# Optimization experiments

Measured on AMD Instinct MI355X. Metric: run time of the kernel, lower is better.

## Reference

```python
"""Hybrid parallel-head-group backbone for a diffusion / flow-matching generator over latent tokens.

Two post-norm (DeepNorm) layers. Each layer has a token-mixing sub-layer and a channel-mixing
sub-layer, both adaLN-modulated by c (latent tokens) or by the learned constant c_ctx (context
tokens). The token-mixing sub-layer uses one combined input projection whose output columns are
split among four parallel head groups: (A) bidirectional S5 diagonal complex SSM + GLU,
(B) chunked gMLP spatial gating, (C) multi-scale centred pooling mixer, (D) bidirectional Mamba-2
SSD. The four outputs are concatenated and passed through one output projection. The
channel mixer is a gated MLP with a depthwise 3x3 convolution over the latent grid
(1-D width-3 over the context sequence). Context tokens form an un-noised prefix sharing all
weights; only the recurrent state of A and D carries from context to latent.

Inputs:  x (BATCH, SEQ, D_MODEL), c (BATCH, D_MODEL), ctx (BATCH, CTX_LEN, D_MODEL), c_ctx (D_MODEL,)
         plus per-layer parameters stacked along a leading DEPTH axis.
Output:  latent stream (BATCH, SEQ, D_MODEL).
"""
import math
import jax, jax.numpy as jnp
from jax import lax

D_MODEL = 2048
BATCH = 2
SEQ = 4096
DEPTH = 2

CTX_LEN = 256
GRID_W = 64
MIX_WIDTH = D_MODEL
N_MIXERS = 4
GROUP_W = MIX_WIDTH // N_MIXERS
S5_CH = 16
S5_GROUPS = GROUP_W // S5_CH
S5_STATE = 64
S5_DT_MIN = 1e-3
S5_DT_MAX = 1e-1
SG_HEADS = 4
SG_HEAD_DIM = GROUP_W // SG_HEADS
SG_CHUNK = 128
POOL_WINDOWS = (2, 4, 8, 16)
POOL_DIM = GROUP_W // len(POOL_WINDOWS)
M2_HEAD_DIM = 64
M2_HEADS = GROUP_W // M2_HEAD_DIM
M2_STATE = 128
M2_GROUPS = 2
M2_CONV = 4
M2_PAD = (M2_CONV // 2, M2_CONV - 1 - M2_CONV // 2)
M2_CHUNK = 128
M2_XBC = GROUP_W + 2 * M2_GROUPS * M2_STATE
M2_DT_MIN = 1e-3
M2_DT_MAX = 1e-1
IN_SIZES = (GROUP_W, GROUP_W, GROUP_W, GROUP_W, GROUP_W, M2_XBC, 2 * M2_HEADS)
IN_WIDTH = 5 * GROUP_W + M2_XBC + 2 * M2_HEADS
FFN_HIDDEN = ((8 * D_MODEL // 3 + 255) // 256) * 256
FFN_CONV = 3
DEEPNORM_ALPHA = (2 * DEPTH) ** 0.25
DEEPNORM_BETA = (8 * DEPTH) ** -0.25
LN_EPS = 1e-5
RMS_EPS = 1e-5


def layer_norm(x, g, b):
    xf = x.astype(jnp.float32)
    mu = jnp.mean(xf, -1, keepdims=True)
    var = jnp.mean(jnp.square(xf - mu), -1, keepdims=True)
    return ((xf - mu) * lax.rsqrt(var + LN_EPS) * g + b).astype(x.dtype)


def modulate(x, shift, scale):
    return x * (1 + scale) + shift


def split_in(p):
    offs, o = [], 0
    for s in IN_SIZES[:-1]:
        o += s
        offs.append(o)
    return jnp.split(p, offs, axis=-1)


def dw_conv1d(x, w, b, pad):
    y = lax.conv_general_dilated(x, w[:, None, :].astype(x.dtype), window_strides=(1,), padding=[pad],
                                 dimension_numbers=('NWC', 'WIO', 'NWC'), feature_group_count=x.shape[-1])
    return y + b.astype(x.dtype)


def _lin_combine(e1, e2):
    a1, b1 = e1
    a2, b2 = e2
    return a2 * a1, a2 * b1 + b2


def s5_states(u, a_bar, b_bar, h0, reverse):
    bu = jnp.einsum('blgh,gph->blgp', u.astype(jnp.complex64), b_bar)
    a = jnp.broadcast_to(a_bar, (1, u.shape[1]) + a_bar.shape)
    a_cum, h = lax.associative_scan(_lin_combine, (a, bu), reverse=reverse, axis=1)
    return h + a_cum * h0[:, None]


def s5_mixer(u_ctx, u_lat, a_re, a_im, b_re, b_im, c_re, c_im, log_step, d, glu_w, glu_b, need_ctx):
    f32 = jnp.float32

    def groups(u):
        return u.astype(f32).reshape(u.shape[0], u.shape[1], S5_GROUPS, S5_CH)

    uc, ul = groups(u_ctx), groups(u_lat)
    ys_ctx, ys_lat = [], []
    for direction, reverse in enumerate((False, True)):
        lam = lax.complex(a_re[direction].astype(f32), a_im[direction].astype(f32))
        step = jnp.exp(log_step[direction].astype(f32))[:, None]
        a_bar = jnp.exp(lam * step)
        b_bar = ((a_bar - 1.0) / lam)[..., None] * lax.complex(b_re[direction].astype(f32),
                                                               b_im[direction].astype(f32))
        c_mat = lax.complex(c_re[direction].astype(f32), c_im[direction].astype(f32))
        h0 = jnp.zeros((uc.shape[0], S5_GROUPS, S5_STATE), jnp.complex64)
        hc = s5_states(uc, a_bar, b_bar, h0, reverse)
        hc_final = hc[:, 0] if reverse else hc[:, -1]
        hl = s5_states(ul, a_bar, b_bar, hc_final, reverse)
        ys_lat.append(jnp.einsum('blgp,ghp->blgh', hl, c_mat).real)
        if need_ctx:
            ys_ctx.append(jnp.einsum('blgp,ghp->blgh', hc, c_mat).real)

    def finish(ys, u, u_orig):
        y = (ys[0] + ys[1] + d.astype(f32).reshape(S5_GROUPS, S5_CH) * u).reshape(u_orig.shape)
        z = jax.nn.gelu(y)
        return (z * jax.nn.sigmoid(z @ glu_w.astype(f32) + glu_b.astype(f32))).astype(u_orig.dtype)

    y_lat = finish(ys_lat, ul, u_lat)
    y_ctx = finish(ys_ctx, uc, u_ctx) if need_ctx else None
    return y_ctx, y_lat


def chunk_gating(u, v, ln_g, ln_b, w_s, b_s):
    bsz, l, _ = u.shape
    u = jax.nn.gelu(u)
    v = jax.nn.gelu(v).reshape(bsz, l // SG_CHUNK, SG_CHUNK, SG_HEADS, SG_HEAD_DIM)
    v = layer_norm(v, ln_g.reshape(SG_HEADS, SG_HEAD_DIM), ln_b.reshape(SG_HEADS, SG_HEAD_DIM))
    s = jnp.einsum('hij,bcjhd->bcihd', w_s, v) + b_s.T[None, None, :, :, None]
    return u * s.reshape(bsz, l, GROUP_W)


def pool_mixer(p, w, bias, scale):
    bsz, l, _ = p.shape
    pf = p.astype(jnp.float32)
    csum = jnp.pad(jnp.cumsum(pf, axis=1), ((0, 0), (1, 0), (0, 0)))
    t = jnp.arange(l)
    outs = []
    for g, win in enumerate(POOL_WINDOWS):
        lo = jnp.clip(t - win // 2, 0, l - 1)
        hi = jnp.clip(t + win // 2 - 1, 0, l - 1)
        sl = slice(g * POOL_DIM, (g + 1) * POOL_DIM)
        cs = csum[..., sl]
        total = jnp.take(cs, hi + 1, axis=1) - jnp.take(cs, lo, axis=1)
        mean = total / (hi - lo + 1).astype(jnp.float32)[None, :, None]
        outs.append(jnp.einsum('blc,cd->bld', mean - pf[..., sl], w[g]))
    y = jnp.concatenate(outs, axis=-1) + bias
    return (y * scale).astype(p.dtype)


def m2_prepare(xbc, dt_raw, conv_w, conv_b, dt_bias):
    f32 = jnp.float32
    xbc = jax.nn.silu(dw_conv1d(xbc, conv_w, conv_b, M2_PAD)).astype(f32)
    bsz, l, _ = xbc.shape
    n_bc = M2_GROUPS * M2_STATE
    rep = M2_HEADS // M2_GROUPS
    xs = xbc[..., :GROUP_W].reshape(bsz, l, M2_HEADS, M2_HEAD_DIM)
    bm = jnp.repeat(xbc[..., GROUP_W:GROUP_W + n_bc].reshape(bsz, l, M2_GROUPS, M2_STATE), rep, axis=2)
    cm = jnp.repeat(xbc[..., GROUP_W + n_bc:].reshape(bsz, l, M2_GROUPS, M2_STATE), rep, axis=2)
    dt = jax.nn.softplus(dt_raw.astype(f32).reshape(bsz, l, 2, M2_HEADS) + dt_bias.astype(f32))
    return xs, bm, cm, dt


def ssd_scan(xs, dt, a, bm, cm, h0, need_y):
    bsz, l, nh, hp = xs.shape
    nc = l // M2_CHUNK

    def chunks(t):
        return t.reshape((bsz, nc, M2_CHUNK) + t.shape[2:])

    xd = chunks(xs * dt[..., None])
    bc, cc = chunks(bm), chunks(cm)
    a_cum = jnp.cumsum(chunks(dt * a), axis=2)
    a_tot = a_cum[:, :, -1]
    decay_end = jnp.exp(a_tot[:, :, None] - a_cum)
    chunk_states = jnp.einsum('bcqhn,bcqh,bcqhp->bchpn', bc, decay_end, xd)

    def step(s, inp):
        tot, st = inp
        return jnp.exp(tot)[..., None, None] * s + st, s

    h_final, h_prev = lax.scan(step, h0, (jnp.moveaxis(a_tot, 1, 0), jnp.moveaxis(chunk_states, 1, 0)))
    if not need_y:
        return None, h_final
    h_prev = jnp.moveaxis(h_prev, 0, 1)
    seg = a_cum[:, :, :, None, :] - a_cum[:, :, None, :, :]
    lower = jnp.tril(jnp.ones((M2_CHUNK, M2_CHUNK), bool))[None, None, :, :, None]
    decay = jnp.exp(jnp.where(lower, seg, -jnp.inf))
    scores = jnp.einsum('bcihn,bcjhn->bcijh', cc, bc) * decay
    y = (jnp.einsum('bcijh,bcjhp->bcihp', scores, xd)
         + jnp.einsum('bcihn,bchpn->bcihp', cc, h_prev) * jnp.exp(a_cum)[..., None])
    return y.reshape(bsz, l, nh, hp), h_final


def ssd_direction(inputs, direction, a, h0, need_y):
    xs, bm, cm, dt = inputs
    dt = dt[:, :, direction]
    if direction == 1:
        xs, bm, cm, dt = (jnp.flip(t, 1) for t in (xs, bm, cm, dt))
    y, h_final = ssd_scan(xs, dt, a, bm, cm, h0, need_y)
    if direction == 1 and y is not None:
        y = jnp.flip(y, 1)
    return y, h_final


def gated_rmsnorm(y, z, w):
    bsz, l, _ = z.shape
    g = (y * jax.nn.silu(z.astype(jnp.float32))).reshape(bsz, l, M2_GROUPS, GROUP_W // M2_GROUPS)
    g = g * lax.rsqrt(jnp.mean(jnp.square(g), -1, keepdims=True) + RMS_EPS)
    return (g.reshape(bsz, l, GROUP_W) * w.astype(jnp.float32)).astype(z.dtype)


def mamba2_mixer(z_ctx, xbc_ctx, dt_ctx, z_lat, xbc_lat, dt_lat, conv_w, conv_b, dt_bias, a_log, d,
                 norm_w, need_ctx):
    ctx_in = m2_prepare(xbc_ctx, dt_ctx, conv_w, conv_b, dt_bias)
    lat_in = m2_prepare(xbc_lat, dt_lat, conv_w, conv_b, dt_bias)
    a = -jnp.exp(a_log.astype(jnp.float32))
    ys_ctx, ys_lat = [], []
    for direction in range(2):
        h0 = jnp.zeros((ctx_in[0].shape[0], M2_HEADS, M2_HEAD_DIM, M2_STATE), jnp.float32)
        y_c, h_c = ssd_direction(ctx_in, direction, a[direction], h0, need_ctx)
        y_l, _ = ssd_direction(lat_in, direction, a[direction], h_c, True)
        ys_lat.append(y_l)
        if need_ctx:
            ys_ctx.append(y_c)
    d_h = d.astype(jnp.float32)[None, None, :, None]

    def finish(ys, xs, z):
        y = (ys[0] + ys[1] + d_h * xs).reshape(z.shape[0], z.shape[1], GROUP_W)
        return gated_rmsnorm(y, z, norm_w)

    y_lat = finish(ys_lat, lat_in[0], z_lat)
    y_ctx = finish(ys_ctx, ctx_in[0], z_ctx) if need_ctx else None
    return y_ctx, y_lat


def conv_ffn(h, w_up, conv_w, conv_b, w_down, rows):
    gate, val = jnp.split(h @ w_up, 2, axis=-1)
    bsz, l, f = gate.shape
    if rows is None:
        gate = dw_conv1d(gate, conv_w[FFN_CONV // 2], conv_b, (FFN_CONV // 2, FFN_CONV // 2))
    else:
        g2 = gate.reshape(bsz, rows, GRID_W, f)
        g2 = lax.conv_general_dilated(g2, conv_w[:, :, None, :].astype(g2.dtype), (1, 1), 'SAME',
                                      dimension_numbers=('NHWC', 'HWIO', 'NHWC'), feature_group_count=f)
        gate = g2.reshape(bsz, l, f) + conv_b.astype(gate.dtype)
    return (jax.nn.gelu(gate) * val) @ w_down


def setup_inputs(seed: int = 0) -> dict:
    key = jax.random.key(seed)
    ks = iter(jax.random.split(key, 64))
    f32 = jnp.float32
    L, D, F = DEPTH, D_MODEL, FFN_HIDDEN

    def nrm(shape, s):
        return s * jax.random.normal(next(ks), shape, f32)

    def unif(shape, lo, hi):
        return jax.random.uniform(next(ks), shape, f32, lo, hi)

    n_idx = jnp.arange(S5_STATE, dtype=f32)
    m2_dt = jnp.exp(unif((L, 2, M2_HEADS), math.log(M2_DT_MIN), math.log(M2_DT_MAX)))
    return {
        'x': nrm((BATCH, SEQ, D), 1.0),
        'c': nrm((BATCH, D), 1.0),
        'ctx': nrm((BATCH, CTX_LEN, D), 1.0),
        'c_ctx': nrm((D,), 1.0),
        'w_ada': nrm((L, D, 6 * D), 0.5 * D ** -0.5),
        'b_ada': nrm((L, 6 * D), 0.01),
        'w_in': nrm((L, D, IN_WIDTH), D ** -0.5),
        'w_out': nrm((L, MIX_WIDTH, D), DEEPNORM_BETA * MIX_WIDTH ** -0.5),
        'ln1_g': 1.0 + nrm((L, D), 0.02),
        'ln1_b': nrm((L, D), 0.02),
        'ln2_g': 1.0 + nrm((L, D), 0.02),
        'ln2_b': nrm((L, D), 0.02),
        's5_a_re': -0.5 + nrm((L, 2, S5_GROUPS, S5_STATE), 0.01),
        's5_a_im': math.pi * n_idx + nrm((L, 2, S5_GROUPS, S5_STATE), 0.01),
        's5_b_re': nrm((L, 2, S5_GROUPS, S5_STATE, S5_CH), (2 * S5_CH) ** -0.5),
        's5_b_im': nrm((L, 2, S5_GROUPS, S5_STATE, S5_CH), (2 * S5_CH) ** -0.5),
        's5_c_re': nrm((L, 2, S5_GROUPS, S5_CH, S5_STATE), 0.5),
        's5_c_im': nrm((L, 2, S5_GROUPS, S5_CH, S5_STATE), 0.5),
        's5_log_step': unif((L, 2, S5_GROUPS), math.log(S5_DT_MIN), math.log(S5_DT_MAX)),
        's5_d': nrm((L, GROUP_W), 1.0),
        's5_glu_w': nrm((L, GROUP_W, GROUP_W), GROUP_W ** -0.5),
        's5_glu_b': nrm((L, GROUP_W), 0.01),
        'sg_ln_g': 1.0 + nrm((L, GROUP_W), 0.02),
        'sg_ln_b': nrm((L, GROUP_W), 0.02),
        'sg_w': nrm((L, SG_HEADS, SG_CHUNK, SG_CHUNK), SG_CHUNK ** -0.5),
        'sg_b': 1.0 + nrm((L, SG_HEADS, SG_CHUNK), 0.01),
        'pool_w': nrm((L, len(POOL_WINDOWS), POOL_DIM, POOL_DIM), POOL_DIM ** -0.5),
        'pool_b': nrm((L, GROUP_W), 0.01),
        'pool_scale': 1.0 + nrm((L, GROUP_W), 0.02),
        'm2_conv_w': nrm((L, M2_CONV, M2_XBC), M2_CONV ** -0.5),
        'm2_conv_b': nrm((L, M2_XBC), 0.01),
        'm2_dt_bias': m2_dt + jnp.log(-jnp.expm1(-m2_dt)),
        'm2_a_log': jnp.log(unif((L, 2, M2_HEADS), 1.0, 16.0)),
        'm2_d': 1.0 + nrm((L, M2_HEADS), 0.01),
        'm2_norm_w': 1.0 + nrm((L, GROUP_W), 0.02),
        'ffn_w_up': nrm((L, D, 2 * F), D ** -0.5),
        'ffn_conv_w': nrm((L, FFN_CONV, FFN_CONV, F), 1.0 / FFN_CONV),
        'ffn_conv_b': nrm((L, F), 0.01),
        'ffn_w_down': nrm((L, F, D), DEEPNORM_BETA * F ** -0.5),
    }


def reference(x, c, ctx, c_ctx, w_ada, b_ada, w_in, w_out, ln1_g, ln1_b, ln2_g, ln2_b,
              s5_a_re, s5_a_im, s5_b_re, s5_b_im, s5_c_re, s5_c_im, s5_log_step, s5_d, s5_glu_w, s5_glu_b,
              sg_ln_g, sg_ln_b, sg_w, sg_b, pool_w, pool_b, pool_scale,
              m2_conv_w, m2_conv_b, m2_dt_bias, m2_a_log, m2_d, m2_norm_w,
              ffn_w_up, ffn_conv_w, ffn_conv_b, ffn_w_down):
    h_lat, h_ctx = x, ctx
    rows = h_lat.shape[1] // GRID_W
    silu_c = jax.nn.silu(c)[:, None, :]
    silu_cc = jax.nn.silu(c_ctx)[None, None, :]
    for i in range(DEPTH):
        need_ctx = i < DEPTH - 1
        m_lat = jnp.split(silu_c @ w_ada[i] + b_ada[i], 6, axis=-1)
        m_ctx = jnp.split(silu_cc @ w_ada[i] + b_ada[i], 6, axis=-1)

        pl = split_in(modulate(h_lat, m_lat[0], m_lat[1]) @ w_in[i])
        pc = split_in(modulate(h_ctx, m_ctx[0], m_ctx[1]) @ w_in[i])
        ya_ctx, ya_lat = s5_mixer(pc[0], pl[0], s5_a_re[i], s5_a_im[i], s5_b_re[i], s5_b_im[i],
                                  s5_c_re[i], s5_c_im[i], s5_log_step[i], s5_d[i], s5_glu_w[i],
                                  s5_glu_b[i], need_ctx)
        yd_ctx, yd_lat = mamba2_mixer(pc[4], pc[5], pc[6], pl[4], pl[5], pl[6], m2_conv_w[i], m2_conv_b[i],
                                      m2_dt_bias[i], m2_a_log[i], m2_d[i], m2_norm_w[i], need_ctx)
        mix_lat = jnp.concatenate([
            ya_lat,
            chunk_gating(pl[1], pl[2], sg_ln_g[i], sg_ln_b[i], sg_w[i], sg_b[i]),
            pool_mixer(pl[3], pool_w[i], pool_b[i], pool_scale[i]),
            yd_lat], axis=-1) @ w_out[i]
        h_lat = layer_norm(DEEPNORM_ALPHA * h_lat + m_lat[2] * mix_lat, ln1_g[i], ln1_b[i])
        if need_ctx:
            mix_ctx = jnp.concatenate([
                ya_ctx,
                chunk_gating(pc[1], pc[2], sg_ln_g[i], sg_ln_b[i], sg_w[i], sg_b[i]),
                pool_mixer(pc[3], pool_w[i], pool_b[i], pool_scale[i]),
                yd_ctx], axis=-1) @ w_out[i]
            h_ctx = layer_norm(DEEPNORM_ALPHA * h_ctx + m_ctx[2] * mix_ctx, ln1_g[i], ln1_b[i])

        f_lat = conv_ffn(modulate(h_lat, m_lat[3], m_lat[4]), ffn_w_up[i], ffn_conv_w[i], ffn_conv_b[i],
                         ffn_w_down[i], rows)
        h_lat = layer_norm(DEEPNORM_ALPHA * h_lat + m_lat[5] * f_lat, ln2_g[i], ln2_b[i])
        if need_ctx:
            f_ctx = conv_ffn(modulate(h_ctx, m_ctx[3], m_ctx[4]), ffn_w_up[i], ffn_conv_w[i], ffn_conv_b[i],
                             ffn_w_down[i], None)
            h_ctx = layer_norm(DEEPNORM_ALPHA * h_ctx + m_ctx[5] * f_ctx, ln2_g[i], ln2_b[i])
    return h_lat
```

## Files before the change

### kernel.hip

```cpp
#include <hip/hip_runtime.h>
#include <hip/hip_cooperative_groups.h>
#include <cstdio>
#include <cstdint>
namespace cg = cooperative_groups;
namespace pg8 {
#define PG8_LAS __attribute__((address_space(3)))
typedef unsigned short bf16_t;
typedef short bf16x8 __attribute__((ext_vector_type(8)));
typedef float f32x4 __attribute__((ext_vector_type(4)));
typedef unsigned u32x4 __attribute__((ext_vector_type(4)));
constexpr int BM = 256, BK = 64, HALF = 128, HTB = HALF * BK * 2  , STAGE_BYTES = 8 * HTB, NXCD = 8, WGM = 8;

__host__ __device__ __forceinline__ int lds_byte(int r, int c) { const int st = (r >> 4) * 2 + (c >> 5), rr = r & 15, cc = c & 31, ob = rr * 64 + cc * 2; return st * 1024 + (ob ^ (((ob >> 9) & 1) << 5)); }
__host__ __device__ __forceinline__ void stage_rc(int b, int& R, int& C) { const int st = b / 1024, sb = b % 1024, swz = sb ^ (((sb >> 9) & 1) << 5); R = (st >> 1) * 16 + swz / 64; C = (st & 1) * 32 + (swz % 64) / 2; }
__host__ __device__ __forceinline__ int perm32(int rho) { const int n = rho >> 4, i = rho & 15; return 8 * (i >> 2) + 4 * n + (i & 3); }

struct Unit { int pm, pn; };
struct Gemm { const bf16_t* A; const bf16_t* Bt; int M, N, K; };

struct StaticOrder {
    int nM, nN, nwg, G, c;
    __host__ __device__ void init(int M, int N, int G_, int c_) { nM = M / BM; nN = N / BM; nwg = nM * nN; G = G_; c = c_; }
    __host__ __device__ bool next(int i, Unit& u) const {
        const long L = (long)i * G + c; if (L >= nwg) return false;
        int wgid = (int)L; { const int q = nwg / NXCD, r = nwg % NXCD, xcd = wgid % NXCD, off = wgid / NXCD; wgid = (xcd < r ? xcd * (q + 1) : r * (q + 1) + (xcd - r) * q) + off; }
        const int nig = WGM * nN, gid = wgid / nig, fm = gid * WGM, gsz = (nM - fm) < WGM ? (nM - fm) : WGM;
        u.pm = fm + ((wgid % nig) % gsz); u.pn = (wgid % nig) / gsz; return true;
    }
    __device__ __forceinline__ void a_ready(const Unit&) const {}
    __device__ __forceinline__ void done(const Unit&) const {}
};

__device__ __forceinline__ unsigned cvt_pk_bf16(float lo, float hi) { unsigned r; asm volatile("v_cvt_pk_bf16_f32 %0, %1, %2" : "=v"(r) : "v"(lo), "v"(hi)); return r; }
typedef float f32x2 __attribute__((ext_vector_type(2)));

template <class Epi, class Sched, bool ALIGN_EPI = false, bool SP2 = false>
__device__ __forceinline__ void gemm_phase(PG8_LAS unsigned char* lds, const Gemm g, const Sched& S, const Epi& E) {
    const int tid = threadIdx.x, wid = __builtin_amdgcn_readfirstlane(tid >> 6), lane = tid & 63, wr = wid >> 2, wc = wid & 3, fr = lane & 15, fq = lane >> 4;
    const int K = g.K, nt = K / BK;
    unsigned voffA[2], voffB[2];
#pragma unroll
    for (int i = 0; i < 2; ++i) { int R, C; stage_rc(tid * 16 + i * 8192, R, C); const int Rb = Epi::PERM ? ((R & ~31) + perm32(R & 31)) : R;
        voffA[i] = (unsigned)(R * K + C) * 2u; voffB[i] = (unsigned)(Rb * K + C) * 2u; }
    const size_t kstep = (size_t)(BK * 2);
    const size_t hstep = (size_t)HALF * K * 2;
    const size_t tstep = 2 * hstep;
    const unsigned ldsw = (unsigned)wid * 1024u;
    const int aoff = lds_byte(wr * 64 + fr, fq * 8), boff = lds_byte(wc * 32 + fr, fq * 8);
#define PG8_SA(b, h) (((b) * 2 + (h)) * HTB)
#define PG8_SB(b, h) ((4 + (b) * 2 + (h)) * HTB)
#define PG8_STAGE(bufoff, gbase, voff) do { _Pragma("unroll") for (int _i = 0; _i < 2; ++_i) \
        __builtin_amdgcn_global_load_lds((const unsigned*)((const char*)(gbase) + (voff)[_i]), (PG8_LAS unsigned*)(lds + (bufoff) + ldsw + _i * 8192), 16, 0, 0); } while (0)
#define PG8_LDA(dst, b, h) do { _Pragma("unroll") for (int m = 0; m < 4; ++m) _Pragma("unroll") for (int k = 0; k < 2; ++k) dst[m][k] = *(const PG8_LAS bf16x8*)(lds + PG8_SA(b, h) + aoff + m * 2048 + k * 1024); } while (0)
#define PG8_LDB(dst, b, h) do { _Pragma("unroll") for (int n = 0; n < 2; ++n) _Pragma("unroll") for (int k = 0; k < 2; ++k) dst[n][k] = *(const PG8_LAS bf16x8*)(lds + PG8_SB(b, h) + boff + n * 2048 + k * 1024); } while (0)
#define PG8_MMA(ai, bj, At, Bt) do { __builtin_amdgcn_s_setprio(1); _Pragma("unroll") for (int m = 0; m < 4; ++m) _Pragma("unroll") for (int n = 0; n < 2; ++n) _Pragma("unroll") for (int k = 0; k < 2; ++k) \
        acc[ai][bj][m][n] = __builtin_amdgcn_mfma_f32_16x16x32_bf16(Bt[n][k], At[m][k], acc[ai][bj][m][n], 0, 0, 0); __builtin_amdgcn_s_setprio(0); } while (0)
#define PG8_WAIT_V(n) asm volatile("s_waitcnt vmcnt(" #n ")" ::: "memory")
#define PG8_WAIT_L(n) asm volatile("s_waitcnt lgkmcnt(" #n ")" ::: "memory")
#define PG8_BAR __builtin_amdgcn_s_barrier()
#define PG8_SCHED __builtin_amdgcn_sched_barrier(0)
    Unit cur, nxt; int ui = 0;
    if (!S.next(0, cur)) return;
    f32x4 acc[2][2][4][2];
#pragma unroll
    for (int a = 0; a < 2; ++a)
#pragma unroll
        for (int b = 0; b < 2; ++b)
#pragma unroll
            for (int m = 0; m < 4; ++m)
#pragma unroll
                for (int n = 0; n < 2; ++n) acc[a][b][m][n] = (f32x4){0.f, 0.f, 0.f, 0.f};
    bf16x8 At[4][2], B0[2][2], B1[2][2];
    const char* cA = (const char*)g.A + (size_t)cur.pm * tstep; const char* cB = (const char*)g.Bt + (size_t)cur.pn * tstep;
    S.a_ready(cur);
    if constexpr (SP2) {
        PG8_STAGE(PG8_SB(0, 0), cB, voffB); PG8_STAGE(PG8_SB(0, 1), cB + hstep, voffB); PG8_STAGE(PG8_SA(0, 0), cA, voffA); PG8_STAGE(PG8_SA(0, 1), cA + hstep, voffA);
        if (wr == 1) PG8_BAR;
        PG8_WAIT_V(2); PG8_BAR;
        PG8_STAGE(PG8_SB(1, 0), cB + kstep, voffB); PG8_STAGE(PG8_SA(1, 0), cA + kstep, voffA); PG8_STAGE(PG8_SB(1, 1), cB + hstep + kstep, voffB);
        PG8_WAIT_V(6); PG8_BAR;
    } else {
        PG8_STAGE(PG8_SB(0, 0), cB, voffB); PG8_STAGE(PG8_SA(0, 0), cA, voffA); PG8_STAGE(PG8_SB(0, 1), cB + hstep, voffB); PG8_STAGE(PG8_SA(0, 1), cA + hstep, voffA);
        if (wr == 1) PG8_BAR;
        PG8_WAIT_V(4); PG8_BAR;
        PG8_STAGE(PG8_SB(1, 0), cB + kstep, voffB); PG8_STAGE(PG8_SA(1, 0), cA + kstep, voffA); PG8_STAGE(PG8_SB(1, 1), cB + hstep + kstep, voffB);
        PG8_WAIT_V(6); PG8_BAR;
    }
    for (;;) {
        const bool has_next = S.next(ui + 1, nxt);
        const char* nA = has_next ? (const char*)g.A + (size_t)nxt.pm * tstep : cA; const char* nB = has_next ? (const char*)g.Bt + (size_t)nxt.pn * tstep : cB;
        for (int t = 0; t < nt; t += 2) {
            const bool last = (t == nt - 2);
            const char* a1 = cA + (size_t)(t + 1) * kstep;
            const char* a2 = last ? nA : cA + (size_t)(t + 2) * kstep; const char* b2 = last ? nB : cB + (size_t)(t + 2) * kstep;
            const char* a3 = a2 + kstep; const char* b3 = b2 + kstep;
            if (last && has_next) S.a_ready(nxt);
            if constexpr (SP2) {
            PG8_LDB(B0, 0, 0); PG8_LDB(B1, 0, 1); PG8_SCHED; PG8_LDA(At, 0, 0); PG8_STAGE(PG8_SA(1, 1), a1 + hstep, voffA);
            PG8_WAIT_V(8); PG8_WAIT_L(0); PG8_BAR; PG8_MMA(0, 0, At, B0); PG8_MMA(0, 1, At, B1); PG8_BAR; PG8_SCHED;
            PG8_LDA(At, 0, 1); PG8_STAGE(PG8_SB(0, 0), b2, voffB); PG8_STAGE(PG8_SB(0, 1), b2 + hstep, voffB); PG8_STAGE(PG8_SA(0, 0), a2, voffA);
            PG8_WAIT_V(8); PG8_WAIT_L(0); PG8_BAR; PG8_MMA(1, 0, At, B0); PG8_MMA(1, 1, At, B1); PG8_BAR; PG8_SCHED;
            PG8_LDB(B0, 1, 0); PG8_LDB(B1, 1, 1); PG8_SCHED; PG8_LDA(At, 1, 0); PG8_STAGE(PG8_SA(0, 1), a2 + hstep, voffA);
            PG8_WAIT_V(8); PG8_WAIT_L(0); PG8_BAR; PG8_MMA(0, 0, At, B0); PG8_MMA(0, 1, At, B1); PG8_BAR; PG8_SCHED;
            PG8_LDA(At, 1, 1); PG8_STAGE(PG8_SB(1, 0), b3, voffB); PG8_STAGE(PG8_SB(1, 1), b3 + hstep, voffB); PG8_STAGE(PG8_SA(1, 0), a3, voffA);
            PG8_WAIT_V(8); PG8_WAIT_L(0); PG8_BAR; PG8_MMA(1, 0, At, B0); PG8_MMA(1, 1, At, B1); PG8_BAR; PG8_SCHED;
            } else {
            PG8_LDB(B0, 0, 0); PG8_SCHED; PG8_LDA(At, 0, 0); PG8_STAGE(PG8_SA(1, 1), a1 + hstep, voffA);
            PG8_WAIT_L(8); PG8_BAR; PG8_WAIT_L(0); PG8_MMA(0, 0, At, B0); PG8_BAR; PG8_SCHED;
            PG8_LDB(B1, 0, 1); PG8_STAGE(PG8_SB(0, 0), b2, voffB);
            PG8_BAR; PG8_WAIT_L(0); PG8_MMA(0, 1, At, B1); PG8_BAR;
            PG8_LDA(At, 0, 1); PG8_STAGE(PG8_SA(0, 0), a2, voffA);
            PG8_BAR; PG8_WAIT_L(0); PG8_MMA(1, 0, At, B0); PG8_BAR; PG8_SCHED;
            PG8_STAGE(PG8_SB(0, 1), b2 + hstep, voffB);
            PG8_WAIT_V(6); PG8_BAR; PG8_MMA(1, 1, At, B1); PG8_BAR;
            PG8_LDB(B0, 1, 0); PG8_SCHED; PG8_LDA(At, 1, 0); PG8_STAGE(PG8_SA(0, 1), a2 + hstep, voffA);
            PG8_WAIT_L(8); PG8_BAR; PG8_WAIT_L(0); PG8_MMA(0, 0, At, B0); PG8_BAR; PG8_SCHED;
            PG8_LDB(B1, 1, 1); PG8_STAGE(PG8_SB(1, 0), b3, voffB);
            PG8_BAR; PG8_WAIT_L(0); PG8_MMA(0, 1, At, B1); PG8_BAR;
            PG8_LDA(At, 1, 1); PG8_STAGE(PG8_SA(1, 0), a3, voffA);
            PG8_BAR; PG8_WAIT_L(0); PG8_MMA(1, 0, At, B0); PG8_BAR; PG8_SCHED;
            PG8_STAGE(PG8_SB(1, 1), b3 + hstep, voffB);
            PG8_WAIT_V(6); PG8_BAR; PG8_MMA(1, 1, At, B1); PG8_BAR;
            }
        }
        if constexpr (ALIGN_EPI) { if (wr == 0) PG8_BAR; }
        if constexpr (!Epi::AFTER_DRAIN) { E(acc, cur, wr, wc, fr, fq); S.done(cur); }
        if (!has_next) break;
#pragma unroll
        for (int a = 0; a < 2; ++a)
#pragma unroll
            for (int b = 0; b < 2; ++b)
#pragma unroll
                for (int m = 0; m < 4; ++m)
#pragma unroll
                    for (int n = 0; n < 2; ++n) acc[a][b][m][n] = (f32x4){0.f, 0.f, 0.f, 0.f};
        cur = nxt; cA = nA; cB = nB; ++ui;
        if constexpr (ALIGN_EPI) { if (wr == 1) PG8_BAR; }
    }
    PG8_WAIT_V(0);
    if constexpr (!ALIGN_EPI) { if (wr == 0) PG8_BAR; }
    PG8_BAR;
    if constexpr (Epi::AFTER_DRAIN) { E.fused(acc, cur, wr, wc, fr, fq, lds, wid, lane); S.done(cur); }
#undef PG8_SA
#undef PG8_SB
#undef PG8_STAGE
#undef PG8_LDA
#undef PG8_LDB
#undef PG8_MMA
#undef PG8_WAIT_V
#undef PG8_WAIT_L
#undef PG8_BAR
#undef PG8_SCHED
}
}


constexpr int DM = 2048, NB = 2, SEQL = 4096, CTXL = 256, DEPTH = 2;
constexpr int ML = NB * SEQL, MC = NB * CTXL, MT = ML + MC;
constexpr int NIN = 3840, NINR = 3600;
constexpr int FF = 5632, FF2 = 11264;
constexpr int GW = 512;
constexpr float ALPHA = 1.4142135623730951f;
constexpr float LN_EPS = 1e-5f, RMS_EPS = 1e-5f;
constexpr int ADA_KS = 16;
constexpr int PC_S5 = 0, PC_SGU = 512, PC_SGV = 1024, PC_POOL = 1536, PC_Z = 2048, PC_XBC = 2560, PC_DT = 3584;
constexpr int MX_S5 = 0, MX_SG = 512, MX_POOL = 1024, MX_SSD = 1536;

enum { I_X = 0, I_C, I_CTX, I_CCTX, I_WADA, I_BADA, I_WIN, I_WOUT, I_LN1G, I_LN1B, I_LN2G, I_LN2B,
       I_S5ARE, I_S5AIM, I_S5BRE, I_S5BIM, I_S5CRE, I_S5CIM, I_S5LS, I_S5D, I_GLUW, I_GLUB,
       I_SGLNG, I_SGLNB, I_SGW, I_SGB, I_POOLW, I_POOLB, I_POOLS,
       I_M2CW, I_M2CB, I_M2DTB, I_M2ALOG, I_M2D, I_M2NW,
       I_WUP, I_FCW, I_FCB, I_WDN, N_IN };

constexpr size_t MiB = 1u << 20;
constexpr size_t WS_CTL = 0;
constexpr size_t WS_MADA = 1 * MiB;
constexpr size_t WS_MPART = 2 * MiB;
constexpr size_t WS_SGWB = 7 * MiB;
constexpr size_t WS_POOLWT = 7 * MiB + 512 * 1024;
constexpr size_t WS_WIN = 8 * MiB;
constexpr size_t WS_WOUT = 40 * MiB;
constexpr size_t WS_WUP = 56 * MiB;
constexpr size_t WS_WDN = 144 * MiB;
constexpr size_t WS_WGLU = 188 * MiB;
constexpr size_t WS_H = 190 * MiB;
constexpr size_t WS_HMOD = 258 * MiB;
constexpr size_t WS_P = 292 * MiB;
constexpr size_t WS_DT = 356 * MiB;
constexpr size_t WS_DTS = 357 * MiB;
constexpr size_t WS_MIX = 358 * MiB;
constexpr size_t WS_Z = 392 * MiB;
constexpr size_t WS_Y5 = 401 * MiB;
constexpr size_t WS_XC = 418 * MiB;
constexpr size_t WS_YD = 452 * MiB;
constexpr size_t WS_GV = 486 * MiB;
constexpr size_t WS_ACT = WS_P;
constexpr size_t WS_S5KT = 673 * MiB;
constexpr size_t WS_S5WS = 676 * MiB;
constexpr size_t WS_S5WC = 692 * MiB;
constexpr size_t WS_S5AQ = 708 * MiB;
constexpr size_t WS_S5S = WS_Y5;
constexpr size_t WS_S5HIN = WS_Y5 + 10 * MiB;
constexpr size_t WS_SST = 709 * MiB;
constexpr size_t WS_SHIN = 743 * MiB;
constexpr size_t WS_SDEC = 760 * MiB;
constexpr size_t WS_END = 767 * MiB;
constexpr int S5Q = 32, S5NCH = MT / S5Q;

constexpr int NWAVES = 8, NTHREADS = 512;
constexpr int LDS_BYTES = 163840;

#define GAS __attribute__((address_space(1)))
#define LAS __attribute__((address_space(3)))
typedef unsigned short bf16;
typedef unsigned v4u __attribute__((ext_vector_type(4)));
typedef unsigned v2u __attribute__((ext_vector_type(2)));
typedef float f32x4 __attribute__((ext_vector_type(4)));

__device__ __forceinline__ unsigned f2bf(float f) { unsigned u = __builtin_bit_cast(unsigned, f); return (u + 0x7fffu + ((u >> 16) & 1u)) >> 16; }
__device__ __forceinline__ unsigned pk2(float lo, float hi) { return f2bf(lo) | (f2bf(hi) << 16); }
__device__ __forceinline__ float bf2f(unsigned short h) { return __builtin_bit_cast(float, (unsigned)h << 16); }
__device__ __forceinline__ float bflo(unsigned w) { return __builtin_bit_cast(float, w << 16); }
__device__ __forceinline__ float bfhi(unsigned w) { return __builtin_bit_cast(float, w & 0xffff0000u); }
__device__ __forceinline__ float sigmoidf_(float x) { return 1.f / (1.f + __expf(-x)); }
__device__ __forceinline__ float siluf_(float x) { return x * sigmoidf_(x); }
__device__ __forceinline__ float gelu_tanh(float x) {
    const float u = 0.7978845608028654f * (x + 0.044715f * x * x * x);
    const float t = 1.f - 2.f / (1.f + __expf(2.f * u));
    return 0.5f * x * (1.f + t);
}
__device__ __forceinline__ float softplusf_(float x) { return x > 20.f ? x : log1pf(expf(x)); }
__device__ __forceinline__ float wave_sum(float v) {
#pragma unroll
    for (int o = 1; o < 64; o <<= 1) v += __shfl_xor(v, o);
    return v;
}

namespace pg8 {
struct EpiIn {
    static constexpr bool PERM = true, AFTER_DRAIN = false;
    bf16_t* P; float* DT;
    __device__ __forceinline__ void operator()(const f32x4 (&acc)[2][2][4][2], const Unit& u, int wr, int wc, int fr, int fq) const {
        const int row0 = u.pm * BM + wr * 64 + fr;
        if (u.pn == 14) {
            if (wc == 0 && fq < 2) {
#pragma unroll
                for (int ai = 0; ai < 2; ++ai)
#pragma unroll
                    for (int m = 0; m < 4; ++m) { float* d = DT + (size_t)(row0 + ai * HALF + m * 16) * 16 + 8 * fq;
                        *(f32x4*)(d) = acc[ai][0][m][0]; *(f32x4*)(d + 4) = acc[ai][0][m][1]; }
            }
            return;
        }
        const int col0 = u.pn * BM + wc * 32 + 8 * fq;
#pragma unroll
        for (int ai = 0; ai < 2; ++ai)
#pragma unroll
            for (int m = 0; m < 4; ++m) { bf16_t* rowp = P + (size_t)(row0 + ai * HALF + m * 16) * NIN + col0;
#pragma unroll
                for (int bj = 0; bj < 2; ++bj) { const f32x4 v0 = acc[ai][bj][m][0], v1 = acc[ai][bj][m][1];
                    u32x4 w; w.x = cvt_pk_bf16(v0[0], v0[1]); w.y = cvt_pk_bf16(v0[2], v0[3]); w.z = cvt_pk_bf16(v1[0], v1[1]); w.w = cvt_pk_bf16(v1[2], v1[3]);
                    *(u32x4*)(rowp + bj * HALF) = w; } }
    }
};
struct EpiStore {
    static constexpr bool PERM = true, AFTER_DRAIN = false;
    bf16_t* O; int ldc;
    __device__ __forceinline__ void operator()(const f32x4 (&acc)[2][2][4][2], const Unit& u, int wr, int wc, int fr, int fq) const {
        const int row0 = u.pm * BM + wr * 64 + fr, col0 = u.pn * BM + wc * 32 + 8 * fq;
#pragma unroll
        for (int ai = 0; ai < 2; ++ai)
#pragma unroll
            for (int m = 0; m < 4; ++m) { bf16_t* rowp = O + (size_t)(row0 + ai * HALF + m * 16) * ldc + col0;
#pragma unroll
                for (int bj = 0; bj < 2; ++bj) { const f32x4 v0 = acc[ai][bj][m][0], v1 = acc[ai][bj][m][1];
                    u32x4 w; w.x = cvt_pk_bf16(v0[0], v0[1]); w.y = cvt_pk_bf16(v0[2], v0[3]); w.z = cvt_pk_bf16(v1[0], v1[1]); w.w = cvt_pk_bf16(v1[2], v1[3]);
                    *(u32x4*)(rowp + bj * HALF) = w; } }
    }
};
struct EpiGlu {
    static constexpr bool PERM = true, AFTER_DRAIN = false;
    const bf16_t* Z; bf16_t* O; const float* bias;
    __device__ __forceinline__ void operator()(const f32x4 (&acc)[2][2][4][2], const Unit& u, int wr, int wc, int fr, int fq) const {
        const int row0 = u.pm * BM + wr * 64 + fr, col0 = u.pn * BM + wc * 32 + 8 * fq;
#pragma unroll
        for (int ai = 0; ai < 2; ++ai)
#pragma unroll
            for (int m = 0; m < 4; ++m) { const int row = row0 + ai * HALF + m * 16;
#pragma unroll
                for (int bj = 0; bj < 2; ++bj) { const int col = col0 + bj * HALF;
                    const u32x4 zz = *(const u32x4*)(Z + (size_t)row * GW + col);
                    const f32x4 b0 = *(const f32x4*)(bias + col), b1 = *(const f32x4*)(bias + col + 4);
                    const f32x4 v0 = acc[ai][bj][m][0] + b0, v1 = acc[ai][bj][m][1] + b1;
                    float o[8];
                    o[0] = bflo(zz.x) * sigmoidf_(v0[0]); o[1] = bfhi(zz.x) * sigmoidf_(v0[1]); o[2] = bflo(zz.y) * sigmoidf_(v0[2]); o[3] = bfhi(zz.y) * sigmoidf_(v0[3]);
                    o[4] = bflo(zz.z) * sigmoidf_(v1[0]); o[5] = bfhi(zz.z) * sigmoidf_(v1[1]); o[6] = bflo(zz.w) * sigmoidf_(v1[2]); o[7] = bfhi(zz.w) * sigmoidf_(v1[3]);
                    u32x4 w; w.x = cvt_pk_bf16(o[0], o[1]); w.y = cvt_pk_bf16(o[2], o[3]); w.z = cvt_pk_bf16(o[4], o[5]); w.w = cvt_pk_bf16(o[6], o[7]);
                    *(u32x4*)(O + (size_t)row * DM + col) = w; } }
    }
};
struct EpiRes {
    static constexpr bool PERM = false, AFTER_DRAIN = false;
    float* H; const float* gate; int vstride;
    __device__ __forceinline__ void operator()(const f32x4 (&acc)[2][2][4][2], const Unit& u, int wr, int wc, int fr, int fq) const {
        const int row0 = u.pm * BM + wr * 64 + fr, col0 = u.pn * BM + wc * 32 + 4 * fq;
        const int var = u.pm < 16 ? 0 : (u.pm < 32 ? 1 : 2);
        const float* gv = gate + (size_t)var * vstride;
#pragma unroll
        for (int bj = 0; bj < 2; ++bj)
#pragma unroll
            for (int n = 0; n < 2; ++n) { const int col = col0 + bj * HALF + n * 16; const f32x4 g4 = *(const f32x4*)(gv + col);
#pragma unroll
                for (int ai = 0; ai < 2; ++ai)
#pragma unroll
                    for (int m = 0; m < 4; ++m) { float* p = H + (size_t)(row0 + ai * HALF + m * 16) * DM + col;
                        const f32x4 hv = *(const f32x4*)p; *(f32x4*)p = hv * ALPHA + g4 * acc[ai][bj][m][n]; } }
    }
};
}

struct Args { const float* in[N_IN]; float* out; unsigned char* ws; };

struct Frame {
    LAS unsigned char* lds;
    int tid, lane, wave, bid, G;
    const __attribute__((address_space(4))) Args* a;
};
#define WSP(T, off) ((T*)(F.a->ws + (off)))

__device__ __forceinline__ void row_seq(int row, int& base, int& t, int& len) {
    if (row < ML) { base = row & ~(SEQL - 1); t = row & (SEQL - 1); len = SEQL; }
    else { base = ML + ((row - ML) & ~(CTXL - 1)); t = (row - ML) & (CTXL - 1); len = CTXL; }
}
__device__ __forceinline__ int proc_row(int q, int dir, int b) {
    if (q < CTXL) { const int t = dir ? (CTXL - 1 - q) : q; return ML + b * CTXL + t; }
    const int ql = q - CTXL; const int t = dir ? (SEQL - 1 - ql) : ql; return b * SEQL + t;
}

__device__ __forceinline__ void transpose_item(const float* W, int K, int N, bf16* WT, LAS float* scr, int item, int nblk, int lane) {
    const int kb = item / nblk, nb = item % nblk, k0 = 64 * kb, n0 = 32 * nb;
    const int nn = n0 + (lane & 31);
#pragma unroll 8
    for (int i = 0; i < 32; ++i) { const int kk = 2 * i + (lane >> 5); scr[kk * 33 + (lane & 31)] = (nn < N) ? W[(size_t)(k0 + kk) * N + nn] : 0.f; }
    asm volatile("s_waitcnt lgkmcnt(0)" ::: "memory");
    const int c = lane & 7;
#pragma unroll
    for (int j = 0; j < 4; ++j) { const int n = (lane >> 3) + 8 * j; const LAS float* s = scr + (8 * c) * 33 + n;
        v4u o; o.x = pk2(s[0 * 33], s[1 * 33]); o.y = pk2(s[2 * 33], s[3 * 33]); o.z = pk2(s[4 * 33], s[5 * 33]); o.w = pk2(s[6 * 33], s[7 * 33]);
        *(v4u*)(WT + (size_t)(n0 + n) * K + k0 + 8 * c) = o; }
    asm volatile("s_waitcnt lgkmcnt(0)" ::: "memory");
}

__device__ __forceinline__ void phase_pro_a(Frame& F) {
    LAS float* scr = (LAS float*)(F.lds + F.wave * 16384);
    const int gw = F.bid * NWAVES + F.wave, NGW = F.G * NWAVES;
    constexpr int I_IN = (DM / 64) * (NIN / 32), I_OUT = (DM / 64) * (DM / 32), I_UP = (DM / 64) * (FF2 / 32), I_DN = (FF / 64) * (DM / 32), I_GL = (GW / 64) * (GW / 32);
    constexpr int PER_L = I_IN + I_OUT + I_UP + I_DN + I_GL;
    for (int it = gw; it < DEPTH * PER_L; it += NGW) {
        const int l = it / PER_L; int r = it % PER_L;
        if (r < I_IN) { transpose_item(F.a->in[I_WIN] + (size_t)l * DM * NINR, DM, NINR, WSP(bf16, WS_WIN) + (size_t)l * NIN * DM, scr, r, NIN / 32, F.lane); continue; } r -= I_IN;
        if (r < I_OUT) { transpose_item(F.a->in[I_WOUT] + (size_t)l * DM * DM, DM, DM, WSP(bf16, WS_WOUT) + (size_t)l * DM * DM, scr, r, DM / 32, F.lane); continue; } r -= I_OUT;
        if (r < I_UP) { transpose_item(F.a->in[I_WUP] + (size_t)l * DM * FF2, DM, FF2, WSP(bf16, WS_WUP) + (size_t)l * FF2 * DM, scr, r, FF2 / 32, F.lane); continue; } r -= I_UP;
        if (r < I_DN) { transpose_item(F.a->in[I_WDN] + (size_t)l * FF * DM, FF, DM, WSP(bf16, WS_WDN) + (size_t)l * DM * FF, scr, r, DM / 32, F.lane); continue; } r -= I_DN;
        transpose_item(F.a->in[I_GLUW] + (size_t)l * GW * GW, GW, GW, WSP(bf16, WS_WGLU) + (size_t)l * GW * GW, scr, r, GW / 32, F.lane);
    }
    constexpr int NCB = 6 * DM / 256, KSL = DM / ADA_KS;
    const float* c = F.a->in[I_C]; const float* cc = F.a->in[I_CCTX];
    for (int job = gw; job < DEPTH * NCB * ADA_KS; job += NGW) {
        const int l = job / (NCB * ADA_KS), r = job % (NCB * ADA_KS), cb = r / ADA_KS, ks = r % ADA_KS;
        const float* W = F.a->in[I_WADA] + (size_t)l * DM * 6 * DM + cb * 256 + F.lane * 4;
        f32x4 a0 = {0.f, 0.f, 0.f, 0.f}, a1 = a0, a2 = a0;
#pragma unroll 4
        for (int k = ks * KSL; k < (ks + 1) * KSL; ++k) {
            const f32x4 w = *(const f32x4*)(W + (size_t)k * 6 * DM);
            const float s0 = siluf_(c[k]), s1 = siluf_(c[DM + k]), s2 = siluf_(cc[k]);
            a0 += w * s0; a1 += w * s1; a2 += w * s2;
        }
        float* mp = WSP(float, WS_MPART) + ((size_t)(l * ADA_KS + ks) * 3) * 6 * DM + cb * 256 + F.lane * 4;
        *(f32x4*)(mp) = a0; *(f32x4*)(mp + 6 * DM) = a1; *(f32x4*)(mp + 2 * 6 * DM) = a2;
    }
}

__device__ __forceinline__ void phase_pro_b(Frame& F) {
    const int gt = F.bid * NTHREADS + F.tid, NGT = F.G * NTHREADS;
    for (int i = gt; i < DEPTH * 3 * 6 * DM; i += NGT) {
        const int l = i / (3 * 6 * DM), r = i % (3 * 6 * DM), v = r / (6 * DM), n = r % (6 * DM);
        float s = F.a->in[I_BADA][l * 6 * DM + n];
        const float* mp = WSP(float, WS_MPART) + ((size_t)(l * ADA_KS) * 3 + v) * 6 * DM + n;
#pragma unroll
        for (int ks = 0; ks < ADA_KS; ++ks) s += mp[(size_t)ks * 3 * 6 * DM];
        WSP(float, WS_MADA)[i] = s;
    }
}
__device__ __forceinline__ const float* mvec(Frame& F, int l, int v, int j) { return WSP(float, WS_MADA) + ((size_t)(l * 3 + v) * 6 + j) * DM; }
__device__ __forceinline__ int row_var(int row) { return row < SEQL ? 0 : (row < ML ? 1 : 2); }

template <bool DO_LN>
__device__ __forceinline__ void row_pass(Frame& F, const float* srcrow, const float* g, const float* b, float* dstrow, bf16* modrow, const float* shift, const float* scale) {
    f32x4 v[8];
#pragma unroll
    for (int j = 0; j < 8; ++j) v[j] = *(const f32x4*)(srcrow + j * 256 + F.lane * 4);
    if (DO_LN) {
        float s = 0.f;
#pragma unroll
        for (int j = 0; j < 8; ++j) s += (v[j][0] + v[j][1]) + (v[j][2] + v[j][3]);
        const float mean = wave_sum(s) * (1.f / DM); float s2 = 0.f;
#pragma unroll
        for (int j = 0; j < 8; ++j) { v[j] = v[j] - mean; s2 += (v[j][0] * v[j][0] + v[j][1] * v[j][1]) + (v[j][2] * v[j][2] + v[j][3] * v[j][3]); }
        const float rstd = 1.f / sqrtf(wave_sum(s2) * (1.f / DM) + LN_EPS);
#pragma unroll
        for (int j = 0; j < 8; ++j) { const f32x4 gg = *(const f32x4*)(g + j * 256 + F.lane * 4), bb = *(const f32x4*)(b + j * 256 + F.lane * 4); v[j] = v[j] * rstd * gg + bb; }
    }
    if (dstrow) {
#pragma unroll
        for (int j = 0; j < 8; ++j) *(f32x4*)(dstrow + j * 256 + F.lane * 4) = v[j];
    }
    if (modrow) {
#pragma unroll
        for (int j = 0; j < 8; ++j) { const f32x4 sh = *(const f32x4*)(shift + j * 256 + F.lane * 4), sc = *(const f32x4*)(scale + j * 256 + F.lane * 4);
            const f32x4 o = v[j] * (sc + 1.f) + sh; v2u w; w.x = pk2(o[0], o[1]); w.y = pk2(o[2], o[3]);
            *(v2u*)(modrow + j * 256 + F.lane * 4) = w; }
    }
}
__device__ __forceinline__ void phase_pro_c(Frame& F) {
    const int gw = F.bid * NWAVES + F.wave, NGW = F.G * NWAVES;
    for (int row = gw; row < MT; row += NGW) {
        const float* src = row < ML ? F.a->in[I_X] + (size_t)row * DM : F.a->in[I_CTX] + (size_t)(row - ML) * DM;
        const int v = row_var(row);
        row_pass<false>(F, src, nullptr, nullptr, WSP(float, WS_H) + (size_t)row * DM, WSP(bf16, WS_HMOD) + (size_t)row * DM, mvec(F, 0, v, 0), mvec(F, 0, v, 1));
    }
}
__device__ __forceinline__ void phase_ln(Frame& F, const float* g, const float* b, int ml, int js, bool final_out, int nrows) {
    const int gw = F.bid * NWAVES + F.wave, NGW = F.G * NWAVES;
    for (int row = gw; row < nrows; row += NGW) {
        const int v = row_var(row);
        float* hrow = WSP(float, WS_H) + (size_t)row * DM;
        if (final_out) row_pass<true>(F, hrow, g, b, F.a->out + (size_t)row * DM, nullptr, nullptr, nullptr);
        else row_pass<true>(F, hrow, g, b, hrow, WSP(bf16, WS_HMOD) + (size_t)row * DM, mvec(F, ml, v, js), mvec(F, ml, v, js + 1));
    }
}

__device__ __forceinline__ void s5_oracle_job(Frame& F, int l, int b, int g) {
    LAS float* hb = (LAS float*)(F.lds);
    LAS float* cs = (LAS float*)(F.lds + 8192);
    const int p = F.lane;
    const bf16* P = WSP(bf16, WS_P);
    float* Y5 = WSP(float, WS_Y5); bf16* Z = WSP(bf16, WS_Z);
    for (int dir = 0; dir < 2; ++dir) {
        const int gi = (l * 2 + dir) * 32 + g;
        const float ar = F.a->in[I_S5ARE][gi * 64 + p], ai = F.a->in[I_S5AIM][gi * 64 + p];
        const float step = expf(F.a->in[I_S5LS][gi]);
        const float e = expf(ar * step); float sn, cn; sincosf(ai * step, &sn, &cn);
        const float abr = e * cn, abi = e * sn;
        const float den = ar * ar + ai * ai;
        const float qr = ((abr - 1.f) * ar + abi * ai) / den, qi = (abi * ar - (abr - 1.f) * ai) / den;
        float bbr[16], bbi[16];
#pragma unroll
        for (int h = 0; h < 16; ++h) { const float br = F.a->in[I_S5BRE][(size_t)(gi * 64 + p) * 16 + h], bi = F.a->in[I_S5BIM][(size_t)(gi * 64 + p) * 16 + h];
            bbr[h] = qr * br - qi * bi; bbi[h] = qr * bi + qi * br; }
        asm volatile("s_waitcnt lgkmcnt(0)" ::: "memory");
#pragma unroll
        for (int ho = 0; ho < 16; ++ho) { cs[(ho * 64 + p) * 2] = F.a->in[I_S5CRE][(size_t)(gi * 16 + ho) * 64 + p]; cs[(ho * 64 + p) * 2 + 1] = F.a->in[I_S5CIM][(size_t)(gi * 16 + ho) * 64 + p]; }
        float hr = 0.f, hi = 0.f;
        for (int blk = 0; blk < (CTXL + SEQL) / 16; ++blk) {
            for (int i = 0; i < 16; ++i) {
                const int row = proc_row(blk * 16 + i, dir, b);
                const v4u u0 = *(const v4u*)(P + (size_t)row * NIN + PC_S5 + g * 16), u1 = *(const v4u*)(P + (size_t)row * NIN + PC_S5 + g * 16 + 8);
                float u[16];
                u[0] = bflo(u0.x); u[1] = bfhi(u0.x); u[2] = bflo(u0.y); u[3] = bfhi(u0.y); u[4] = bflo(u0.z); u[5] = bfhi(u0.z); u[6] = bflo(u0.w); u[7] = bfhi(u0.w);
                u[8] = bflo(u1.x); u[9] = bfhi(u1.x); u[10] = bflo(u1.y); u[11] = bfhi(u1.y); u[12] = bflo(u1.z); u[13] = bfhi(u1.z); u[14] = bflo(u1.w); u[15] = bfhi(u1.w);
                float bur = 0.f, bui = 0.f;
#pragma unroll
                for (int h = 0; h < 16; ++h) { bur += bbr[h] * u[h]; bui += bbi[h] * u[h]; }
                const float nr = abr * hr - abi * hi + bur, ni = abr * hi + abi * hr + bui;
                hr = nr; hi = ni;
                hb[(i * 64 + p) * 2] = hr; hb[(i * 64 + p) * 2 + 1] = hi;
            }
            asm volatile("s_waitcnt lgkmcnt(0)" ::: "memory");
            {
                const int i = F.lane >> 2, ho4 = (F.lane & 3) * 4;
                float y[4] = {0.f, 0.f, 0.f, 0.f};
                for (int pp = 0; pp < 64; ++pp) { const float xr = hb[(i * 64 + pp) * 2], xi = hb[(i * 64 + pp) * 2 + 1];
#pragma unroll
                    for (int j = 0; j < 4; ++j) y[j] += xr * cs[((ho4 + j) * 64 + pp) * 2] - xi * cs[((ho4 + j) * 64 + pp) * 2 + 1]; }
                const int row = proc_row(blk * 16 + i, dir, b);
                float* yp = Y5 + (size_t)row * GW + g * 16 + ho4;
                if (dir == 0) { *(f32x4*)yp = (f32x4){y[0], y[1], y[2], y[3]}; }
                else {
                    const f32x4 yf = *(const f32x4*)yp;
                    const v2u uu = *(const v2u*)(P + (size_t)row * NIN + PC_S5 + g * 16 + ho4);
                    const float* dd = F.a->in[I_S5D] + l * GW + g * 16 + ho4;
                    const float z0 = gelu_tanh(yf[0] + y[0] + dd[0] * bflo(uu.x)), z1 = gelu_tanh(yf[1] + y[1] + dd[1] * bfhi(uu.x));
                    const float z2 = gelu_tanh(yf[2] + y[2] + dd[2] * bflo(uu.y)), z3 = gelu_tanh(yf[3] + y[3] + dd[3] * bfhi(uu.y));
                    v2u w; w.x = pk2(z0, z1); w.y = pk2(z2, z3);
                    *(v2u*)(Z + (size_t)row * GW + g * 16 + ho4) = w;
                }
            }
            asm volatile("s_waitcnt vmcnt(0) lgkmcnt(0)" ::: "memory");
        }
        asm volatile("s_waitcnt vmcnt(0) lgkmcnt(0)" ::: "memory");
    }
}

typedef short bf16x8v __attribute__((ext_vector_type(8)));
__device__ __forceinline__ size_t s5_gi(int l, int dir, int g) { return (size_t)((l * 2 + dir) * 32 + g); }
__device__ __forceinline__ void s5_tables_job(Frame& F, int l, int dir, int g) {
    LAS float* pw = (LAS float*)(F.lds);
    LAS float* bb = (LAS float*)(F.lds + 33 * 64 * 8);
    LAS float* cc = (LAS float*)(F.lds + 33 * 64 * 8 + 8192);
    const size_t gi = s5_gi(l, dir, g);
    __syncthreads();
    if (F.tid < 64) {
        const int p = F.tid;
        const float ar = F.a->in[I_S5ARE][gi * 64 + p], ai = F.a->in[I_S5AIM][gi * 64 + p];
        const float step = expf(F.a->in[I_S5LS][gi]);
        for (int n = 0; n <= S5Q; ++n) { const float e = expf(ar * step * (float)n); float sn, cn; sincosf(ai * step * (float)n, &sn, &cn); pw[(n * 64 + p) * 2] = e * cn; pw[(n * 64 + p) * 2 + 1] = e * sn; }
        const float e = expf(ar * step); float sn, cn; sincosf(ai * step, &sn, &cn);
        const float abr = e * cn, abi = e * sn, den = ar * ar + ai * ai;
        const float qr = ((abr - 1.f) * ar + abi * ai) / den, qi = (abi * ar - (abr - 1.f) * ai) / den;
        for (int h = 0; h < 16; ++h) { const float br = F.a->in[I_S5BRE][(gi * 64 + p) * 16 + h], bi = F.a->in[I_S5BIM][(gi * 64 + p) * 16 + h];
            bb[(p * 16 + h) * 2] = qr * br - qi * bi; bb[(p * 16 + h) * 2 + 1] = qr * bi + qi * br; }
        for (int ho = 0; ho < 16; ++ho) { cc[(ho * 64 + p) * 2] = F.a->in[I_S5CRE][(gi * 16 + ho) * 64 + p]; cc[(ho * 64 + p) * 2 + 1] = F.a->in[I_S5CIM][(gi * 16 + ho) * 64 + p]; }
        float* aq = WSP(float, WS_S5AQ) + (gi * 64 + p) * 2;
        const float eq = expf(ar * step * (float)S5Q); float snq, cnq; sincosf(ai * step * (float)S5Q, &snq, &cnq);
        aq[0] = eq * cnq; aq[1] = eq * snq;
    }
    __syncthreads();
    bf16* KT = WSP(bf16, WS_S5KT) + gi * 33 * 256;
    for (int e = F.tid; e < 33 * 256; e += NTHREADS) {
        const int tau = e / 256 - 1, ho = (e >> 4) & 15, hi = e & 15;
        float v = 0.f;
        if (tau >= 0) {
            for (int p = 0; p < 64; ++p) {
                const float cr = cc[(ho * 64 + p) * 2], ci = cc[(ho * 64 + p) * 2 + 1], pr = pw[(tau * 64 + p) * 2], pi = pw[(tau * 64 + p) * 2 + 1];
                const float xr = cr * pr - ci * pi, xi = cr * pi + ci * pr;
                v += xr * bb[(p * 16 + hi) * 2] - xi * bb[(p * 16 + hi) * 2 + 1];
            }
            if (dir == 0 && tau == 0 && ho == hi) v += F.a->in[I_S5D][l * GW + g * 16 + ho];
        }
        KT[e] = (bf16)f2bf(v);
    }
    bf16* WSt = WSP(bf16, WS_S5WS) + gi * 128 * 512;
    for (int e = F.tid; e < 128 * 512; e += NTHREADS) {
        const int p2 = e >> 9, sh = e & 511, sidx = sh >> 4, hi = sh & 15, p = p2 & 63;
        const int n = dir ? sidx : (S5Q - 1 - sidx);
        const float pr = pw[(n * 64 + p) * 2], pi = pw[(n * 64 + p) * 2 + 1], br = bb[(p * 16 + hi) * 2], bi = bb[(p * 16 + hi) * 2 + 1];
        const float v = (p2 < 64) ? (pr * br - pi * bi) : (pr * bi + pi * br);
        WSt[e] = (bf16)f2bf(v);
    }
    bf16* WCt = WSP(bf16, WS_S5WC) + gi * 512 * 128;
    for (int e = F.tid; e < 512 * 128; e += NTHREADS) {
        const int th = e >> 7, p2 = e & 127, t = th >> 4, ho = th & 15, p = p2 & 63;
        const int n = dir ? (S5Q - t) : (t + 1);
        const float pr = pw[(n * 64 + p) * 2], pi = pw[(n * 64 + p) * 2 + 1], cr = cc[(ho * 64 + p) * 2], ci = cc[(ho * 64 + p) * 2 + 1];
        const float v = (p2 < 64) ? (cr * pr - ci * pi) : -(cr * pi + ci * pr);
        WCt[e] = (bf16)f2bf(v);
    }
    __syncthreads();
}
__device__ __forceinline__ void s5_state_job(Frame& F, int l, int g, int cs) {
    const int col = F.lane & 15, kq = F.lane >> 4, mq = F.wave & 3, dir = F.wave >> 2;
    const int ch = cs * 16 + col; const size_t row0 = (size_t)ch * S5Q;
    const bf16* P = WSP(bf16, WS_P);
    bf16x8v U[16];
#pragma unroll
    for (int ks = 0; ks < 16; ++ks) U[ks] = *(const bf16x8v*)(P + (row0 + 2 * ks + (kq >> 1)) * NIN + PC_S5 + g * 16 + 8 * (kq & 1));
    const bf16* WSt = WSP(bf16, WS_S5WS) + s5_gi(l, dir, g) * 128 * 512;
    float* S = WSP(float, WS_S5S);
#pragma unroll
    for (int mt = 0; mt < 2; ++mt) {
        const int mtile = mq * 2 + mt;
        f32x4 acc = {0.f, 0.f, 0.f, 0.f};
        const bf16* ap = WSt + (size_t)(mtile * 16 + col) * 512 + kq * 8;
#pragma unroll
        for (int ks = 0; ks < 16; ++ks) { const bf16x8v A = *(const bf16x8v*)(ap + ks * 32); acc = __builtin_amdgcn_mfma_f32_16x16x32_bf16(A, U[ks], acc, 0, 0, 0); }
        *(f32x4*)(S + (((size_t)ch * 2 + dir) * 32 + g) * 128 + mtile * 16 + 4 * kq) = acc;
    }
}
__device__ __forceinline__ void s5_scan(Frame& F, int l, int idx) {
    const int p = idx & 63, g = (idx >> 6) & 31, dir = (idx >> 11) & 1, b = idx >> 12;
    const float* aq = WSP(float, WS_S5AQ) + (s5_gi(l, dir, g) * 64 + p) * 2;
    const float qr = aq[0], qi = aq[1];
    const float* S = WSP(float, WS_S5S); bf16* HIN = WSP(bf16, WS_S5HIN);
    float hr = 0.f, hi = 0.f;
    constexpr int NC = CTXL / S5Q, NL = SEQL / S5Q;
#pragma unroll 8
    for (int st = 0; st < NC + NL; ++st) {
        int ch;
        if (st < NC) ch = 256 + b * NC + (dir ? NC - 1 - st : st); else ch = b * NL + (dir ? NL - 1 - (st - NC) : (st - NC));
        const size_t o = (((size_t)ch * 2 + dir) * 32 + g) * 128 + p;
        const float sr = S[o], si = S[o + 64];
        HIN[o] = (bf16)f2bf(hr); HIN[o + 64] = (bf16)f2bf(hi);
        const float nr = qr * hr - qi * hi + sr, ni = qr * hi + qi * hr + si;
        hr = nr; hi = ni;
    }
}
__device__ __forceinline__ void s5_out_job(Frame& F, int l, int g, int cs) {
    const int col = F.lane & 15, kq = F.lane >> 4;
    const int ch = cs * 16 + col; const size_t row0 = (size_t)ch * S5Q;
    const bf16* P = WSP(bf16, WS_P);
    bf16x8v U[16], Hf[4], Hb[4];
#pragma unroll
    for (int ks = 0; ks < 16; ++ks) U[ks] = *(const bf16x8v*)(P + (row0 + 2 * ks + (kq >> 1)) * NIN + PC_S5 + g * 16 + 8 * (kq & 1));
    const bf16* HIN = WSP(bf16, WS_S5HIN);
#pragma unroll
    for (int k4 = 0; k4 < 4; ++k4) { Hf[k4] = *(const bf16x8v*)(HIN + (((size_t)ch * 2 + 0) * 32 + g) * 128 + k4 * 32 + kq * 8); Hb[k4] = *(const bf16x8v*)(HIN + (((size_t)ch * 2 + 1) * 32 + g) * 128 + k4 * 32 + kq * 8); }
    const bf16* KTf = WSP(bf16, WS_S5KT) + s5_gi(l, 0, g) * 33 * 256 + col * 16 + 8 * (kq & 1);
    const bf16* KTb = WSP(bf16, WS_S5KT) + s5_gi(l, 1, g) * 33 * 256 + col * 16 + 8 * (kq & 1);
    const bf16* WCf = WSP(bf16, WS_S5WC) + s5_gi(l, 0, g) * 512 * 128 + (size_t)col * 128 + kq * 8;
    const bf16* WCb = WSP(bf16, WS_S5WC) + s5_gi(l, 1, g) * 512 * 128 + (size_t)col * 128 + kq * 8;
    bf16* Z = WSP(bf16, WS_Z);
#pragma unroll 1
    for (int tt = 0; tt < 4; ++tt) {
        const int t = F.wave * 4 + tt;
        f32x4 acc = {0.f, 0.f, 0.f, 0.f};
#pragma unroll
        for (int ks = 0; ks < 16; ++ks) {
            const int sidx = 2 * ks + (kq >> 1);
            if (2 * ks <= t) { int tau = t - sidx; tau = tau < 0 ? -1 : tau; const bf16x8v A = *(const bf16x8v*)(KTf + (tau + 1) * 256); acc = __builtin_amdgcn_mfma_f32_16x16x32_bf16(A, U[ks], acc, 0, 0, 0); }
            if (2 * ks + 1 >= t) { int tau = sidx - t; tau = tau < 0 ? -1 : tau; const bf16x8v A = *(const bf16x8v*)(KTb + (tau + 1) * 256); acc = __builtin_amdgcn_mfma_f32_16x16x32_bf16(A, U[ks], acc, 0, 0, 0); }
        }
#pragma unroll
        for (int k4 = 0; k4 < 4; ++k4) {
            const bf16x8v A0 = *(const bf16x8v*)(WCf + (size_t)t * 16 * 128 + k4 * 32); acc = __builtin_amdgcn_mfma_f32_16x16x32_bf16(A0, Hf[k4], acc, 0, 0, 0);
            const bf16x8v A1 = *(const bf16x8v*)(WCb + (size_t)t * 16 * 128 + k4 * 32); acc = __builtin_amdgcn_mfma_f32_16x16x32_bf16(A1, Hb[k4], acc, 0, 0, 0);
        }
        v2u w; w.x = pk2(gelu_tanh(acc[0]), gelu_tanh(acc[1])); w.y = pk2(gelu_tanh(acc[2]), gelu_tanh(acc[3]));
        *(v2u*)(Z + (row0 + t) * GW + g * 16 + 4 * kq) = w;
    }
}

constexpr int SPITCH = 136;
constexpr int L_XT = 0, L_B = 256 * SPITCH * 2, L_C = L_B + 128 * SPITCH * 2, L_DTV = L_C + 128 * SPITCH * 2, L_CUM = L_DTV + 4096, L_E = L_CUM + 4096;
static_assert(L_E + 64 <= LDS_BYTES, "SSD LDS map");

template <bool TR>
__device__ __forceinline__ void ssd_stage(Frame& F, int l, int cj, int xch0, int nch, LAS bf16* dst) {
    const bf16* P = WSP(bf16, WS_P);
    const int r0 = cj * 128; int base, t0, len; row_seq(r0, base, t0, len);
    const int ncv = nch >> 3;
    const float* cw = F.a->in[I_M2CW] + (size_t)l * 4 * 1024 + xch0; const float* cb = F.a->in[I_M2CB] + l * 1024 + xch0;
    for (int item = F.tid; item < ncv * 16; item += NTHREADS) {
        const int cv = item % ncv, ts = item / ncv, c8 = cv * 8, tq = ts * 8;
        float w[4][8], bsv[8];
#pragma unroll
        for (int k = 0; k < 4; ++k) { const f32x4 a = *(const f32x4*)(cw + k * 1024 + c8), b = *(const f32x4*)(cw + k * 1024 + c8 + 4);
            w[k][0] = a[0]; w[k][1] = a[1]; w[k][2] = a[2]; w[k][3] = a[3]; w[k][4] = b[0]; w[k][5] = b[1]; w[k][6] = b[2]; w[k][7] = b[3]; }
        { const f32x4 a = *(const f32x4*)(cb + c8), b = *(const f32x4*)(cb + c8 + 4); bsv[0] = a[0]; bsv[1] = a[1]; bsv[2] = a[2]; bsv[3] = a[3]; bsv[4] = b[0]; bsv[5] = b[1]; bsv[6] = b[2]; bsv[7] = b[3]; }
        v4u raw[11];
#pragma unroll
        for (int i = 0; i < 11; ++i) { const int t = t0 + tq - 2 + i;
            raw[i] = (t >= 0 && t < len) ? *(const v4u*)(P + (size_t)(base + t) * NIN + PC_XBC + xch0 + c8) : (v4u){0u, 0u, 0u, 0u}; }
        unsigned pk[8][4];
#pragma unroll
        for (int i = 0; i < 8; ++i) {
            float o[8];
#pragma unroll
            for (int e = 0; e < 8; ++e) o[e] = bsv[e];
#pragma unroll
            for (int k = 0; k < 4; ++k) { const v4u r = raw[i + k];
                o[0] += w[k][0] * bflo(r.x); o[1] += w[k][1] * bfhi(r.x); o[2] += w[k][2] * bflo(r.y); o[3] += w[k][3] * bfhi(r.y);
                o[4] += w[k][4] * bflo(r.z); o[5] += w[k][5] * bfhi(r.z); o[6] += w[k][6] * bflo(r.w); o[7] += w[k][7] * bfhi(r.w); }
#pragma unroll
            for (int e = 0; e < 8; ++e) o[e] = siluf_(o[e]);
            if (TR) {
#pragma unroll
                for (int e = 0; e < 8; ++e) { const unsigned hb = f2bf(o[e]); if (i & 1) pk[e][i >> 1] |= hb << 16; else pk[e][i >> 1] = hb; }
            } else {
                v4u q; q.x = pk2(o[0], o[1]); q.y = pk2(o[2], o[3]); q.z = pk2(o[4], o[5]); q.w = pk2(o[6], o[7]);
                *(LAS v4u*)(dst + (tq + i) * SPITCH + c8) = q;
            }
        }
        if (TR) {
#pragma unroll
            for (int e = 0; e < 8; ++e) { v4u q; q.x = pk[e][0]; q.y = pk[e][1]; q.z = pk[e][2]; q.w = pk[e][3]; *(LAS v4u*)(dst + (c8 + e) * SPITCH + tq) = q; }
        }
    }
}
__device__ __forceinline__ void ssd_dt_cum(Frame& F, int l, int cj, int gi) {
    LAS float* dtv = (LAS float*)(F.lds + L_DTV); LAS float* cum = (LAS float*)(F.lds + L_CUM); LAS float* Ea = (LAS float*)(F.lds + L_E);
    const int hd = F.wave, dir = hd >> 2, h = gi * 4 + (hd & 3);
    const float* DT = WSP(float, WS_DT);
    const float bias = F.a->in[I_M2DTB][l * 16 + dir * 8 + h];
    const float a = -expf(F.a->in[I_M2ALOG][l * 16 + dir * 8 + h]);
    const int q0 = 2 * F.lane;
    const float dt0 = softplusf_(DT[(size_t)(cj * 128 + q0) * 16 + dir * 8 + h] + bias), dt1 = softplusf_(DT[(size_t)(cj * 128 + q0 + 1) * 16 + dir * 8 + h] + bias);
    const float da0 = dt0 * a, da1 = dt1 * a;
    float ps = da0 + da1;
#pragma unroll
    for (int o = 1; o < 64; o <<= 1) { const float t = __shfl_up(ps, o); if (F.lane >= o) ps += t; }
    const float tot = __shfl(ps, 63);
    float c0, c1;
    if (dir == 0) { c0 = ps - da1; c1 = ps; } else { c0 = tot - (ps - da0 - da1); c1 = tot - (ps - da1); }
    dtv[hd * 128 + q0] = dt0; dtv[hd * 128 + q0 + 1] = dt1; cum[hd * 128 + q0] = c0; cum[hd * 128 + q0 + 1] = c1;
    if (F.lane == 0) Ea[hd] = tot;
}
__device__ __forceinline__ void unpack8(const bf16x8v v, float (&o)[8]) {
    const v4u u = __builtin_bit_cast(v4u, v);
    o[0] = bflo(u.x); o[1] = bfhi(u.x); o[2] = bflo(u.y); o[3] = bfhi(u.y); o[4] = bflo(u.z); o[5] = bfhi(u.z); o[6] = bflo(u.w); o[7] = bfhi(u.w);
}
__device__ __forceinline__ bf16x8v pack8(const float (&o)[8]) {
    v4u u; u.x = pk2(o[0], o[1]); u.y = pk2(o[2], o[3]); u.z = pk2(o[4], o[5]); u.w = pk2(o[6], o[7]);
    return __builtin_bit_cast(bf16x8v, u);
}
__device__ __forceinline__ void ssd_state_job(Frame& F, int l, int cj, int gi) {
    LAS bf16* XT = (LAS bf16*)(F.lds + L_XT); LAS bf16* BT = (LAS bf16*)(F.lds + L_B);
    LAS float* dtv = (LAS float*)(F.lds + L_DTV); LAS float* cum = (LAS float*)(F.lds + L_CUM); LAS float* Ea = (LAS float*)(F.lds + L_E);
    __syncthreads();
    ssd_stage<true>(F, l, cj, gi * 256, 256, XT);
    ssd_stage<true>(F, l, cj, 512 + gi * 128, 128, BT);
    ssd_dt_cum(F, l, cj, gi);
    __syncthreads();
    const int fr = F.lane & 15, kq = F.lane >> 4, nt = F.wave;
    bf16x8v BTf[4];
#pragma unroll
    for (int ks = 0; ks < 4; ++ks) BTf[ks] = *(const LAS bf16x8v*)(BT + (16 * nt + fr) * SPITCH + ks * 32 + kq * 8);
    float* SST = WSP(float, WS_SST); float* DEC = WSP(float, WS_SDEC);
#pragma unroll 1
    for (int hd = 0; hd < 8; ++hd) {
        const int hl = hd & 3; const float E = Ea[hd];
        float wq[4][8];
#pragma unroll
        for (int ks = 0; ks < 4; ++ks)
#pragma unroll
            for (int e = 0; e < 8; ++e) { const int q = ks * 32 + kq * 8 + e; wq[ks][e] = dtv[hd * 128 + q] * __expf(E - cum[hd * 128 + q]); }
#pragma unroll
        for (int pt = 0; pt < 4; ++pt) {
            f32x4 acc = {0.f, 0.f, 0.f, 0.f};
#pragma unroll
            for (int ks = 0; ks < 4; ++ks) {
                const bf16x8v raw = *(const LAS bf16x8v*)(XT + (hl * 64 + pt * 16 + fr) * SPITCH + ks * 32 + kq * 8);
                float xv[8]; unpack8(raw, xv);
#pragma unroll
                for (int e = 0; e < 8; ++e) xv[e] *= wq[ks][e];
                acc = __builtin_amdgcn_mfma_f32_16x16x32_bf16(BTf[ks], pack8(xv), acc, 0, 0, 0);
            }
            *(f32x4*)(SST + ((size_t)((cj * 2 + gi) * 8 + hd) * 64 + pt * 16 + fr) * 128 + 16 * nt + 4 * kq) = acc;
        }
        if (F.tid == 0) DEC[(cj * 2 + gi) * 8 + hd] = __expf(E);
    }
}
__device__ __forceinline__ void ssd_scan(Frame& F, int idx) {
    const int n4 = idx & 31, p = (idx >> 5) & 63, hdg = (idx >> 11) & 15, b = idx >> 15;
    const int dir = (hdg >> 2) & 1;
    const float* SST = WSP(float, WS_SST); const float* DEC = WSP(float, WS_SDEC); bf16* HIN = WSP(bf16, WS_SHIN);
    f32x4 h = {0.f, 0.f, 0.f, 0.f};
#pragma unroll 2
    for (int st = 0; st < 34; ++st) {
        const int cj = st < 2 ? 64 + b * 2 + (dir ? 1 - st : st) : b * 32 + (dir ? 31 - (st - 2) : st - 2);
        const size_t o = ((size_t)(cj * 16 + hdg) * 64 + p) * 128 + n4 * 4;
        const f32x4 sv = *(const f32x4*)(SST + o); const float d = DEC[cj * 16 + hdg];
        v2u w; w.x = pk2(h[0], h[1]); w.y = pk2(h[2], h[3]);
        *(v2u*)(HIN + o) = w;
        h = h * d + sv;
    }
}
__device__ __forceinline__ void ssd_y_job(Frame& F, int l, int cj, int gi) {
    LAS bf16* XT = (LAS bf16*)(F.lds + L_XT); LAS bf16* BM = (LAS bf16*)(F.lds + L_B); LAS bf16* CM = (LAS bf16*)(F.lds + L_C);
    LAS float* dtv = (LAS float*)(F.lds + L_DTV); LAS float* cum = (LAS float*)(F.lds + L_CUM);
    __syncthreads();
    ssd_stage<true>(F, l, cj, gi * 256, 256, XT);
    ssd_stage<false>(F, l, cj, 512 + gi * 128, 128, BM);
    ssd_stage<false>(F, l, cj, 768 + gi * 128, 128, CM);
    ssd_dt_cum(F, l, cj, gi);
    __syncthreads();
    const int fr = F.lane & 15, kq = F.lane >> 4, w = F.wave, i = 16 * w + fr;
    bf16x8v Cf[4];
#pragma unroll
    for (int ks = 0; ks < 4; ++ks) Cf[ks] = *(const LAS bf16x8v*)(CM + i * SPITCH + ks * 32 + kq * 8);
    f32x4 GT[8];
#pragma unroll
    for (int jt = 0; jt < 8; ++jt) { f32x4 a = {0.f, 0.f, 0.f, 0.f};
#pragma unroll
        for (int ks = 0; ks < 4; ++ks) { const bf16x8v A = *(const LAS bf16x8v*)(BM + (16 * jt + fr) * SPITCH + ks * 32 + kq * 8); a = __builtin_amdgcn_mfma_f32_16x16x32_bf16(A, Cf[ks], a, 0, 0, 0); }
        GT[jt] = a; }
    const bf16* P = WSP(bf16, WS_P); const bf16* HIN = WSP(bf16, WS_SHIN);
    const size_t row = (size_t)cj * 128 + i;
    f32x4 gq[4][4]; float ss = 0.f;
#pragma unroll
    for (int hl = 0; hl < 4; ++hl) {
        f32x4 accY[4];
#pragma unroll
        for (int pt = 0; pt < 4; ++pt) accY[pt] = (f32x4){0.f, 0.f, 0.f, 0.f};
        const float dh = F.a->in[I_M2D][l * 8 + gi * 4 + hl];
#pragma unroll 1
        for (int dir = 0; dir < 2; ++dir) {
            const int hd = dir * 4 + hl;
            int io = i; asm volatile("" : "+v"(io));
            const float ci = cum[hd * 128 + i];
#pragma unroll
            for (int kk = 0; kk < 4; ++kk) {
                const bool rel = dir == 0 ? (32 * kk <= 16 * w + 15) : (32 * kk + 31 >= 16 * w);
                if (rel) {
                    float sv[8];
#pragma unroll
                    for (int e = 0; e < 8; ++e) {
                        const int j = 32 * kk + 16 * (e >> 2) + 4 * kq + (e & 3);
                        const float g = GT[2 * kk + (e >> 2)][e & 3];
                        const bool valid = dir == 0 ? (j <= io) : (j >= io);
                        float v = valid ? g * __expf(ci - cum[hd * 128 + j]) * dtv[hd * 128 + j] : 0.f;
                        if (dir == 0 && j == io) v += dh;
                        sv[e] = v;
                    }
                    const bf16x8v Bf = pack8(sv);
#pragma unroll
                    for (int pt = 0; pt < 4; ++pt) {
                        const LAS bf16* xp = XT + (hl * 64 + pt * 16 + fr) * SPITCH + 32 * kk + 4 * kq;
                        const v2u a0 = *(const LAS v2u*)(xp), a1 = *(const LAS v2u*)(xp + 16);
                        v4u au; au.x = a0.x; au.y = a0.y; au.z = a1.x; au.w = a1.y;
                        accY[pt] = __builtin_amdgcn_mfma_f32_16x16x32_bf16(__builtin_bit_cast(bf16x8v, au), Bf, accY[pt], 0, 0, 0);
                    }
                }
            }
            const float ei = __expf(ci);
            const bf16* hp = HIN + ((size_t)((cj * 2 + gi) * 8 + hd) * 64 + fr) * 128 + kq * 8;
#pragma unroll
            for (int pt = 0; pt < 4; ++pt) {
                f32x4 tmp = {0.f, 0.f, 0.f, 0.f};
#pragma unroll
                for (int ks = 0; ks < 4; ++ks) { const bf16x8v A = *(const bf16x8v*)(hp + (size_t)(pt * 16) * 128 + ks * 32); tmp = __builtin_amdgcn_mfma_f32_16x16x32_bf16(A, Cf[ks], tmp, 0, 0, 0); }
                accY[pt] += tmp * ei;
            }
        }
#pragma unroll
        for (int pt = 0; pt < 4; ++pt) {
            const v2u zz = *(const v2u*)(P + row * NIN + PC_Z + gi * 256 + hl * 64 + pt * 16 + 4 * kq);
            f32x4 gv; gv[0] = accY[pt][0] * siluf_(bflo(zz.x)); gv[1] = accY[pt][1] * siluf_(bfhi(zz.x)); gv[2] = accY[pt][2] * siluf_(bflo(zz.y)); gv[3] = accY[pt][3] * siluf_(bfhi(zz.y));
            ss += (gv[0] * gv[0] + gv[1] * gv[1]) + (gv[2] * gv[2] + gv[3] * gv[3]);
            gq[hl][pt] = gv;
        }
    }
    ss += __shfl_xor(ss, 16); ss += __shfl_xor(ss, 32);
    const float rs = 1.f / sqrtf(ss * (1.f / 256.f) + RMS_EPS);
    bf16* MIX = WSP(bf16, WS_MIX);
#pragma unroll
    for (int hl = 0; hl < 4; ++hl)
#pragma unroll
        for (int pt = 0; pt < 4; ++pt) {
            const int ch = gi * 256 + hl * 64 + pt * 16 + 4 * kq;
            const f32x4 nw = *(const f32x4*)(F.a->in[I_M2NW] + l * GW + ch);
            const f32x4 o = gq[hl][pt] * rs * nw;
            v2u wv; wv.x = pk2(o[0], o[1]); wv.y = pk2(o[2], o[3]);
            *(v2u*)(MIX + row * DM + MX_SSD + ch) = wv;
        }
}

__device__ __forceinline__ void sg_job(Frame& F, int l, int cj, int hh) {
    LAS bf16* VT = (LAS bf16*)(F.lds);
    const bf16* P = WSP(bf16, WS_P); bf16* MIX = WSP(bf16, WS_MIX);
    const int r0 = cj * 128;
    __syncthreads();
    {
        const int d = F.lane * 2;
        const float g0 = F.a->in[I_SGLNG][l * GW + hh * 128 + d], g1 = F.a->in[I_SGLNG][l * GW + hh * 128 + d + 1];
        const float b0 = F.a->in[I_SGLNB][l * GW + hh * 128 + d], b1 = F.a->in[I_SGLNB][l * GW + hh * 128 + d + 1];
#pragma unroll 4
        for (int jj = 0; jj < 16; ++jj) {
            const int j = F.wave * 16 + jj;
            const unsigned w = *(const unsigned*)(P + (size_t)(r0 + j) * NIN + PC_SGV + hh * 128 + d);
            const float a0 = gelu_tanh(bflo(w)), a1 = gelu_tanh(bfhi(w));
            const float mean = wave_sum(a0 + a1) * (1.f / 128.f);
            const float d0 = a0 - mean, d1 = a1 - mean;
            const float rstd = 1.f / sqrtf(wave_sum(d0 * d0 + d1 * d1) * (1.f / 128.f) + LN_EPS);
            VT[d * SPITCH + j] = (bf16)f2bf(d0 * rstd * g0 + b0);
            VT[(d + 1) * SPITCH + j] = (bf16)f2bf(d1 * rstd * g1 + b1);
        }
    }
    __syncthreads();
    const int fr = F.lane & 15, kq = F.lane >> 4, i = 16 * F.wave + fr;
    const bf16* Wb = WSP(bf16, WS_SGWB) + (size_t)(l * 4 + hh) * 128 * 128 + (size_t)i * 128 + kq * 8;
    bf16x8v Wf[4];
#pragma unroll
    for (int ks = 0; ks < 4; ++ks) Wf[ks] = *(const bf16x8v*)(Wb + ks * 32);
    const float bs = F.a->in[I_SGB][(l * 4 + hh) * 128 + i];
    const size_t row = (size_t)r0 + i;
#pragma unroll
    for (int dt = 0; dt < 8; ++dt) {
        f32x4 acc = {0.f, 0.f, 0.f, 0.f};
#pragma unroll
        for (int ks = 0; ks < 4; ++ks) { const bf16x8v A = *(const LAS bf16x8v*)(VT + (16 * dt + fr) * SPITCH + ks * 32 + kq * 8); acc = __builtin_amdgcn_mfma_f32_16x16x32_bf16(A, Wf[ks], acc, 0, 0, 0); }
        const int dch = hh * 128 + 16 * dt + 4 * kq;
        const v2u uu = *(const v2u*)(P + row * NIN + PC_SGU + dch);
        v2u o; o.x = pk2(gelu_tanh(bflo(uu.x)) * (acc[0] + bs), gelu_tanh(bfhi(uu.x)) * (acc[1] + bs)); o.y = pk2(gelu_tanh(bflo(uu.y)) * (acc[2] + bs), gelu_tanh(bfhi(uu.y)) * (acc[3] + bs));
        *(v2u*)(MIX + row * DM + MX_SG + dch) = o;
    }
}
__device__ __forceinline__ void pool_job(Frame& F, int l, int cj, int gp) {
    LAS bf16* Mm = (LAS bf16*)(F.lds);
    const bf16* P = WSP(bf16, WS_P); bf16* MIX = WSP(bf16, WS_MIX);
    const int r0 = cj * 128, win = 2 << gp; int base, t0, len; row_seq(r0, base, t0, len);
    __syncthreads();
    for (int item = F.tid; item < 128 * 16; item += NTHREADS) {
        const int tk = item >> 4, c8 = (item & 15) * 8, t = t0 + tk;
        int lo = t - win / 2; if (lo < 0) lo = 0; int hi = t + win / 2 - 1; if (hi > len - 1) hi = len - 1;
        float sacc[8];
#pragma unroll
        for (int e = 0; e < 8; ++e) sacc[e] = 0.f;
        const bf16* pc = P + (size_t)base * NIN + PC_POOL + gp * 128 + c8;
        for (int k = lo; k <= hi; ++k) { const v4u r = *(const v4u*)(pc + (size_t)k * NIN);
            sacc[0] += bflo(r.x); sacc[1] += bfhi(r.x); sacc[2] += bflo(r.y); sacc[3] += bfhi(r.y); sacc[4] += bflo(r.z); sacc[5] += bfhi(r.z); sacc[6] += bflo(r.w); sacc[7] += bfhi(r.w); }
        const float inv = 1.f / (float)(hi - lo + 1);
        const v4u sf = *(const v4u*)(pc + (size_t)t * NIN);
        v4u q; q.x = pk2(sacc[0] * inv - bflo(sf.x), sacc[1] * inv - bfhi(sf.x)); q.y = pk2(sacc[2] * inv - bflo(sf.y), sacc[3] * inv - bfhi(sf.y));
        q.z = pk2(sacc[4] * inv - bflo(sf.z), sacc[5] * inv - bfhi(sf.z)); q.w = pk2(sacc[6] * inv - bflo(sf.w), sacc[7] * inv - bfhi(sf.w));
        *(LAS v4u*)(Mm + tk * SPITCH + c8) = q;
    }
    __syncthreads();
    const int fr = F.lane & 15, kq = F.lane >> 4, i = 16 * F.wave + fr;
    bf16x8v Mf[4];
#pragma unroll
    for (int ks = 0; ks < 4; ++ks) Mf[ks] = *(const LAS bf16x8v*)(Mm + i * SPITCH + ks * 32 + kq * 8);
    const bf16* Wt = WSP(bf16, WS_POOLWT) + (size_t)(l * 4 + gp) * 128 * 128 + (size_t)fr * 128 + kq * 8;
    const size_t row = (size_t)r0 + i;
#pragma unroll
    for (int dt = 0; dt < 8; ++dt) {
        f32x4 acc = {0.f, 0.f, 0.f, 0.f};
#pragma unroll
        for (int ks = 0; ks < 4; ++ks) { const bf16x8v A = *(const bf16x8v*)(Wt + (size_t)(16 * dt) * 128 + ks * 32); acc = __builtin_amdgcn_mfma_f32_16x16x32_bf16(A, Mf[ks], acc, 0, 0, 0); }
        const int dch = gp * 128 + 16 * dt + 4 * kq;
        const f32x4 pb = *(const f32x4*)(F.a->in[I_POOLB] + l * GW + dch), ps = *(const f32x4*)(F.a->in[I_POOLS] + l * GW + dch);
        const f32x4 ov = (acc + pb) * ps;
        v2u o; o.x = pk2(ov[0], ov[1]); o.y = pk2(ov[2], ov[3]);
        *(v2u*)(MIX + row * DM + MX_POOL + dch) = o;
    }
}
__device__ __forceinline__ void sgpool_tables(Frame& F) {
    const int gt = F.bid * NTHREADS + F.tid, NGT = F.G * NTHREADS;
    bf16* sgw = WSP(bf16, WS_SGWB); bf16* pwt = WSP(bf16, WS_POOLWT);
    for (int e = gt; e < DEPTH * 4 * 128 * 128; e += NGT) {
        sgw[e] = (bf16)f2bf(F.a->in[I_SGW][e]);
        const int d = (e >> 7) & 127, c = e & 127, lg = e >> 14;
        pwt[e] = (bf16)f2bf(F.a->in[I_POOLW][(size_t)lg * 16384 + c * 128 + d]);
    }
}
__device__ __forceinline__ void ssd_prep_oracle(Frame& F, int l) {
    const int gt = F.bid * NTHREADS + F.tid, NGT = F.G * NTHREADS;
    const bf16* P = WSP(bf16, WS_P); float* XC = WSP(float, WS_XC);
    const float* cw = F.a->in[I_M2CW] + (size_t)l * 4 * 1024; const float* cb = F.a->in[I_M2CB] + l * 1024;
    for (int i = gt; i < MT * 1024; i += NGT) {
        const int row = i >> 10, ch = i & 1023; int base, t, len; row_seq(row, base, t, len);
        float a = cb[ch];
#pragma unroll
        for (int k = 0; k < 4; ++k) { const int tt = t - 2 + k; if (tt >= 0 && tt < len) a += cw[k * 1024 + ch] * bf2f(P[(size_t)(base + tt) * NIN + PC_XBC + ch]); }
        XC[i] = siluf_(a);
    }
    const float* dtr = WSP(float, WS_DT); float* dts = WSP(float, WS_DTS);
    for (int i = gt; i < MT * 16; i += NGT) dts[i] = softplusf_(dtr[i] + F.a->in[I_M2DTB][l * 16 + (i & 15)]);
}
__device__ __forceinline__ void ssd_scan_oracle_job(Frame& F, int l, int b, int hd, int dir) {
    LAS float* xs = (LAS float*)(F.lds);
    LAS float* Bs = (LAS float*)(F.lds + 8192);
    LAS float* Cs = (LAS float*)(F.lds + 8192 + 16384);
    LAS float* ds = (LAS float*)(F.lds + 8192 + 32768);
    LAS float* yb = (LAS float*)(F.lds + 8192 + 32768 + 256);
    LAS int* rws = (LAS int*)(F.lds + 8192 + 32768 + 256 + 8192);
    const float* XC = WSP(float, WS_XC); const float* dts = WSP(float, WS_DTS); float* YD = WSP(float, WS_YD) + (size_t)dir * MT * GW;
    const int p = F.tid >> 3, nq = F.tid & 7, n0 = nq * 16, grp = hd >> 2;
    const float a = -expf(F.a->in[I_M2ALOG][l * 16 + dir * 8 + hd]);
    float hs[16];
#pragma unroll
    for (int k = 0; k < 16; ++k) hs[k] = 0.f;
    for (int q0 = 0; q0 < CTXL + SEQL; q0 += 32) {
        __syncthreads();
        for (int idx = F.tid; idx < 32 * 64; idx += NTHREADS) { const int i = idx >> 6, c = idx & 63; const int row = proc_row(q0 + i, dir, b); xs[idx] = XC[(size_t)row * 1024 + hd * 64 + c]; }
        for (int idx = F.tid; idx < 32 * 128; idx += NTHREADS) { const int i = idx >> 7, n = idx & 127; const int row = proc_row(q0 + i, dir, b);
            Bs[idx] = XC[(size_t)row * 1024 + 512 + grp * 128 + n]; Cs[idx] = XC[(size_t)row * 1024 + 768 + grp * 128 + n]; }
        if (F.tid < 32) { const int row = proc_row(q0 + F.tid, dir, b); ds[F.tid] = dts[(size_t)row * 16 + dir * 8 + hd]; rws[F.tid] = row; }
        __syncthreads();
        for (int i = 0; i < 32; ++i) {
            const float dt = ds[i], da = expf(dt * a), xd = xs[i * 64 + p] * dt;
            float part = 0.f;
#pragma unroll
            for (int k = 0; k < 16; ++k) { hs[k] = da * hs[k] + xd * Bs[i * 128 + n0 + k]; part += Cs[i * 128 + n0 + k] * hs[k]; }
            part += __shfl_xor(part, 1); part += __shfl_xor(part, 2); part += __shfl_xor(part, 4);
            if (nq == 0) yb[i * 64 + p] = part;
        }
        __syncthreads();
        for (int idx = F.tid; idx < 32 * 64; idx += NTHREADS) { const int i = idx >> 6, c = idx & 63; YD[(size_t)rws[i] * GW + hd * 64 + c] = yb[idx]; }
    }
    __syncthreads();
}
__device__ __forceinline__ void ssd_finish_oracle(Frame& F, int l) {
    const int gw = F.bid * NWAVES + F.wave, NGW = F.G * NWAVES;
    const float* XC = WSP(float, WS_XC); const float* YD = WSP(float, WS_YD); const bf16* P = WSP(bf16, WS_P); bf16* MIX = WSP(bf16, WS_MIX);
    for (int row = gw; row < MT; row += NGW) {
#pragma unroll
        for (int j = 0; j < 2; ++j) {
            const int ch = j * 256 + F.lane * 4;
            const f32x4 y0 = *(const f32x4*)(YD + (size_t)row * GW + ch), y1 = *(const f32x4*)(YD + (size_t)(MT + row) * GW + ch), xv = *(const f32x4*)(XC + (size_t)row * 1024 + ch);
            const float dh = F.a->in[I_M2D][l * 8 + (ch >> 6)];
            const v2u zz = *(const v2u*)(P + (size_t)row * NIN + PC_Z + ch);
            f32x4 gq; float zf[4] = {bflo(zz.x), bfhi(zz.x), bflo(zz.y), bfhi(zz.y)};
#pragma unroll
            for (int k = 0; k < 4; ++k) gq[k] = (y0[k] + y1[k] + dh * xv[k]) * siluf_(zf[k]);
            const float ss = wave_sum((gq[0] * gq[0] + gq[1] * gq[1]) + (gq[2] * gq[2] + gq[3] * gq[3]));
            const float rs = 1.f / sqrtf(ss * (1.f / 256.f) + RMS_EPS);
            const f32x4 nw = *(const f32x4*)(F.a->in[I_M2NW] + l * GW + ch);
            v2u w; w.x = pk2(gq[0] * rs * nw[0], gq[1] * rs * nw[1]); w.y = pk2(gq[2] * rs * nw[2], gq[3] * rs * nw[3]);
            *(v2u*)(MIX + (size_t)row * DM + MX_SSD + ch) = w;
        }
    }
}
__device__ __forceinline__ void sg_oracle_job(Frame& F, int l, int cj, int hh) {
    LAS float* v = (LAS float*)(F.lds);
    const bf16* P = WSP(bf16, WS_P); bf16* MIX = WSP(bf16, WS_MIX);
    const int r0 = cj * 128;
    __syncthreads();
    for (int j = F.wave; j < 128; j += NWAVES) {
        const unsigned w = *(const unsigned*)(P + (size_t)(r0 + j) * NIN + PC_SGV + hh * 128 + F.lane * 2);
        const float a0 = gelu_tanh(bflo(w)), a1 = gelu_tanh(bfhi(w));
        const float mean = wave_sum(a0 + a1) * (1.f / 128.f);
        const float d0 = a0 - mean, d1 = a1 - mean;
        const float rstd = 1.f / sqrtf(wave_sum(d0 * d0 + d1 * d1) * (1.f / 128.f) + LN_EPS);
        const int d = F.lane * 2;
        v[j * 128 + d] = d0 * rstd * F.a->in[I_SGLNG][l * GW + hh * 128 + d] + F.a->in[I_SGLNB][l * GW + hh * 128 + d];
        v[j * 128 + d + 1] = d1 * rstd * F.a->in[I_SGLNG][l * GW + hh * 128 + d + 1] + F.a->in[I_SGLNB][l * GW + hh * 128 + d + 1];
    }
    __syncthreads();
    const int d = F.tid & 127, ig = F.tid >> 7;
    const float* ws = F.a->in[I_SGW] + (size_t)(l * 4 + hh) * 128 * 128;
    for (int ii = 0; ii < 32; ++ii) {
        const int i = ig * 32 + ii;
        float s = F.a->in[I_SGB][(l * 4 + hh) * 128 + i];
        for (int j = 0; j < 128; ++j) s += ws[i * 128 + j] * v[j * 128 + d];
        const float uu = gelu_tanh(bf2f(P[(size_t)(r0 + i) * NIN + PC_SGU + hh * 128 + d]));
        MIX[(size_t)(r0 + i) * DM + MX_SG + hh * 128 + d] = (bf16)f2bf(uu * s);
    }
    __syncthreads();
}
__device__ __forceinline__ void pool_oracle_job(Frame& F, int l, int tile, int gp) {
    LAS float* m = (LAS float*)(F.lds);
    const bf16* P = WSP(bf16, WS_P); bf16* MIX = WSP(bf16, WS_MIX);
    const int r0 = tile * 32, win = 2 << gp;
    __syncthreads();
    for (int idx = F.tid; idx < 32 * 128; idx += NTHREADS) {
        const int i = idx >> 7, c = idx & 127; int base, t, len; row_seq(r0 + i, base, t, len);
        int lo = t - win / 2; if (lo < 0) lo = 0; int hi = t + win / 2 - 1; if (hi > len - 1) hi = len - 1;
        float s = 0.f;
        for (int k = lo; k <= hi; ++k) s += bf2f(P[(size_t)(base + k) * NIN + PC_POOL + gp * 128 + c]);
        m[idx] = s / (float)(hi - lo + 1) - bf2f(P[(size_t)(r0 + i) * NIN + PC_POOL + gp * 128 + c]);
    }
    __syncthreads();
    const int d = F.tid & 127, ig = F.tid >> 7;
    const float* w = F.a->in[I_POOLW] + (size_t)(l * 4 + gp) * 128 * 128;
    for (int ii = 0; ii < 8; ++ii) {
        const int i = ig * 8 + ii; float s = 0.f;
        for (int c = 0; c < 128; ++c) s += m[i * 128 + c] * w[c * 128 + d];
        s = (s + F.a->in[I_POOLB][l * GW + gp * 128 + d]) * F.a->in[I_POOLS][l * GW + gp * 128 + d];
        MIX[(size_t)(r0 + i) * DM + MX_POOL + gp * 128 + d] = (bf16)f2bf(s);
    }
    __syncthreads();
}
__device__ __forceinline__ void ffn_act_oracle(Frame& F, int l, int nrows) {
    const int gt = F.bid * NTHREADS + F.tid, NGT = F.G * NTHREADS;
    const bf16* GV = WSP(bf16, WS_GV); bf16* ACT = WSP(bf16, WS_ACT);
    const float* cw = F.a->in[I_FCW] + (size_t)l * 9 * FF; const float* cb = F.a->in[I_FCB] + l * FF;
    constexpr int FV = FF / 8;
    for (int i = gt; i < nrows * FV; i += NGT) {
        const int row = i / FV, f0 = (i % FV) * 8;
        float a[8];
#pragma unroll
        for (int k = 0; k < 8; ++k) a[k] = cb[f0 + k];
        if (row < ML) {
            const int b = row >> 12, t = row & 4095, r = t >> 6, c = t & 63;
            for (int dr = -1; dr <= 1; ++dr) for (int dc = -1; dc <= 1; ++dc) {
                const int rr = r + dr, c2 = c + dc; if (rr < 0 || rr > 63 || c2 < 0 || c2 > 63) continue;
                const v4u g = *(const v4u*)(GV + (size_t)(b * SEQL + rr * 64 + c2) * FF2 + f0);
                const float* w = cw + ((dr + 1) * 3 + (dc + 1)) * FF + f0;
                a[0] += w[0] * bflo(g.x); a[1] += w[1] * bfhi(g.x); a[2] += w[2] * bflo(g.y); a[3] += w[3] * bfhi(g.y);
                a[4] += w[4] * bflo(g.z); a[5] += w[5] * bfhi(g.z); a[6] += w[6] * bflo(g.w); a[7] += w[7] * bfhi(g.w);
            }
        } else {
            int base, t, len; row_seq(row, base, t, len);
            for (int k = 0; k < 3; ++k) { const int tt = t + k - 1; if (tt < 0 || tt >= len) continue;
                const v4u g = *(const v4u*)(GV + (size_t)(base + tt) * FF2 + f0);
                const float* w = cw + (3 + k) * FF + f0;
                a[0] += w[0] * bflo(g.x); a[1] += w[1] * bfhi(g.x); a[2] += w[2] * bflo(g.y); a[3] += w[3] * bfhi(g.y);
                a[4] += w[4] * bflo(g.z); a[5] += w[5] * bfhi(g.z); a[6] += w[6] * bflo(g.w); a[7] += w[7] * bfhi(g.w);
            }
        }
        const v4u vv = *(const v4u*)(GV + (size_t)row * FF2 + FF + f0);
        v4u o;
        o.x = pk2(gelu_tanh(a[0]) * bflo(vv.x), gelu_tanh(a[1]) * bfhi(vv.x)); o.y = pk2(gelu_tanh(a[2]) * bflo(vv.y), gelu_tanh(a[3]) * bfhi(vv.y));
        o.z = pk2(gelu_tanh(a[4]) * bflo(vv.z), gelu_tanh(a[5]) * bfhi(vv.z)); o.w = pk2(gelu_tanh(a[6]) * bflo(vv.w), gelu_tanh(a[7]) * bfhi(vv.w));
        *(v4u*)(ACT + (size_t)row * FF + f0) = o;
    }
}

constexpr int PH_PRO_A = 0, PH_PRO_B = 1, PH_PRO_C = 2, PH_L0 = 3, NPH_L = 11, N_PHASES = PH_L0 + DEPTH * NPH_L;


typedef GAS unsigned gu32;
#define RLX_AGENT __ATOMIC_RELAXED, __HIP_MEMORY_SCOPE_AGENT
constexpr int CW_BAR = 4096;
constexpr int LDS_ST_OFF = LDS_BYTES - 64;
#define XB_TMO      128
#define XB_XCNT(j)  (256  + 64 * (j))
#define XB_XSUB(j)  (1280 + 64 * (j))
#define XB_XGEN(j)  (2304 + 64 * (j))
#define XB_TOP      3328
#define XB_TOPGEN   3392
#define XCD_BAR_WORDS 3456
#define XB_SPIN_CAP (1u << 18)

__device__ __forceinline__ unsigned xb_ld(unsigned* p)              { return __hip_atomic_load(p, __ATOMIC_RELAXED, __HIP_MEMORY_SCOPE_AGENT); }
__device__ __forceinline__ unsigned xb_add(unsigned* p, unsigned v) { return __hip_atomic_fetch_add(p, v, __ATOMIC_RELAXED, __HIP_MEMORY_SCOPE_AGENT); }
__device__ __forceinline__ unsigned xb_xcc_id() { return (unsigned)__builtin_amdgcn_s_getreg((3 << 11) | 20) & 0xFu; }
#define XB_SPIN(cond, bar) do { unsigned _sp = 0; while (cond) { __builtin_amdgcn_s_sleep(1); \
    if ((++_sp & 255u) == 0u) { if (xb_ld(&(bar)[XB_TMO])) break; if (_sp > XB_SPIN_CAP) { atomicAdd(&(bar)[XB_TMO], 1u); break; } } } } while (0)

struct XcdBarrier {
    unsigned* bar; unsigned x;
    volatile LAS unsigned* st;
};

__device__ __forceinline__ XcdBarrier xcd_barrier_post(unsigned* bar, volatile LAS unsigned* st) {
    XcdBarrier b; b.bar = bar; b.x = xb_xcc_id(); b.st = st;
    if (threadIdx.x == 0) (void)xb_add(&bar[XB_XCNT(b.x)], 1u);
    return b;
}
__device__ __forceinline__ void xcd_barrier_complete(unsigned* bar, unsigned x, unsigned& nloc, unsigned& nx) {
    const unsigned G = gridDim.x * gridDim.y * gridDim.z;
    unsigned sum, cnt, mine, sp = 0u;
    for (;;) {
        sum = 0u; cnt = 0u; mine = 0u;
#pragma unroll
        for (unsigned j = 0; j < 16; ++j) { const unsigned c = xb_ld(&bar[XB_XCNT(j)]); sum += c; cnt += (c > 0u) ? 1u : 0u; mine = (j == x) ? c : mine; }
        if (sum == G) break;
        __builtin_amdgcn_s_sleep(1);
        if ((++sp & 255u) == 0u) { if (xb_ld(&bar[XB_TMO])) break; if (sp > XB_SPIN_CAP) { atomicAdd(&bar[XB_TMO], 1u); break; } }
    }
    nloc = mine > 0u ? mine : 1u; nx = cnt > 0u ? cnt : 1u;
}

__device__ __forceinline__ void xcd_barrier(const XcdBarrier& b) {
    asm volatile("s_waitcnt vmcnt(0)" ::: "memory");
    __syncthreads();
    if (threadIdx.x == 0) {
        unsigned* bar = b.bar;
        __builtin_amdgcn_s_waitcnt(0);
        unsigned nloc = b.st[0], nx = b.st[1];
        if (nloc == 0u) { xcd_barrier_complete(bar, b.x, nloc, nx); b.st[0] = nloc; b.st[1] = nx; }
        const unsigned old = xb_add(&bar[XB_XSUB(b.x)], 1u);
        const unsigned gen = old / nloc;
        if (old + 1u == (gen + 1u) * nloc) {
            __builtin_amdgcn_fence(__ATOMIC_RELEASE, "agent");
            asm volatile("s_waitcnt vmcnt(0)" ::: "memory");
            const unsigned og = xb_add(&bar[XB_TOP], 1u);
            const unsigned tg = og / nx;
            if (og + 1u == (tg + 1u) * nx) xb_add(&bar[XB_TOPGEN], 1u);
            else XB_SPIN(xb_ld(&bar[XB_TOPGEN]) == tg, bar);
            __builtin_amdgcn_fence(__ATOMIC_ACQUIRE, "agent");
            xb_add(&bar[XB_XGEN(b.x)], 1u);
            asm volatile("s_waitcnt vmcnt(0)" ::: "memory");
        } else {
            XB_SPIN(xb_ld(&bar[XB_XGEN(b.x)]) == gen, bar);
            __builtin_amdgcn_fence(__ATOMIC_ACQUIRE, "agent");
            asm volatile("s_waitcnt vmcnt(0)" ::: "memory");
        }
    }
    __syncthreads();
}


__device__ __forceinline__ void grid_bar() {
    XcdBarrier b; b.bar = (unsigned*)((const __attribute__((address_space(4))) Args*)__builtin_amdgcn_kernarg_segment_ptr())->ws + CW_BAR; b.x = xb_xcc_id();
    extern __shared__ __attribute__((aligned(16))) unsigned char lds_raw_[];
    b.st = (volatile LAS unsigned*)((LAS unsigned char*)lds_raw_ + LDS_ST_OFF);
    xcd_barrier(b);
}
template <int PH>
__device__ __forceinline__ void run_phase(LAS unsigned char* ldsp) {
    Frame F;
    F.lds = ldsp;
    { int t_ = threadIdx.x; asm volatile("" : "+v"(t_)); F.tid = t_; }
    F.lane = F.tid & 63; F.wave = __builtin_amdgcn_readfirstlane(F.tid >> 6);
    { int b_ = blockIdx.x, g_ = gridDim.x; asm volatile("" : "+s"(b_), "+s"(g_)); F.bid = b_; F.G = g_; }
    { const __attribute__((address_space(4))) Args* ap = (const __attribute__((address_space(4))) Args*)__builtin_amdgcn_kernarg_segment_ptr(); asm volatile("" : "+s"(ap)); F.a = ap; }
    if constexpr (PH == PH_PRO_A) { phase_pro_a(F); sgpool_tables(F); for (int j = F.bid; j < DEPTH * 2 * 32; j += F.G) s5_tables_job(F, j >> 6, (j >> 5) & 1, j & 31); }
    else if constexpr (PH == PH_PRO_B) phase_pro_b(F);
    else if constexpr (PH == PH_PRO_C) phase_pro_c(F);
    else {
        constexpr int l = (PH - PH_L0) / NPH_L, sp = (PH - PH_L0) % NPH_L;
        constexpr int MR = (l == DEPTH - 1) ? ML : MT;
        if constexpr (sp == 0) {
            pg8::Gemm g{WSP(bf16, WS_HMOD), WSP(bf16, WS_WIN) + (size_t)l * NIN * DM, MT, NIN, DM}; pg8::StaticOrder S; S.init(MT, NIN, F.G, F.bid);
            pg8::EpiIn E{WSP(bf16, WS_P), WSP(float, WS_DT)};
            pg8::gemm_phase<pg8::EpiIn, pg8::StaticOrder, true, true>(F.lds, g, S, E);
        } else if constexpr (sp == 1) {
            for (int j = F.bid; j < 136 + 32 * 17; j += F.G) { if (j < 136) ssd_state_job(F, l, j >> 1, j & 1); else s5_state_job(F, l, (j - 136) % 32, (j - 136) / 32); }
            constexpr int NCJ = (l == DEPTH - 1) ? 64 : 68;
            for (int j = F.bid; j < NCJ * 8; j += F.G) { if (j & 1) pool_job(F, l, j >> 3, (j >> 1) & 3); else sg_job(F, l, j >> 3, (j >> 1) & 3); }
        } else if constexpr (sp == 2) {
            if (F.bid < 128) ssd_scan(F, F.bid * NTHREADS + F.tid);
            else if (F.bid < 144) s5_scan(F, l, (F.bid - 128) * NTHREADS + F.tid);
        } else if constexpr (sp == 3) {
            constexpr int NSSD = (l == DEPTH - 1) ? 128 : 136, NS5 = 32 * ((l == DEPTH - 1) ? 16 : 17);
            for (int j = F.bid; j < NSSD + NS5; j += F.G) { if (j < NSSD) ssd_y_job(F, l, j >> 1, j & 1); else s5_out_job(F, l, (j - NSSD) % 32, (j - NSSD) / 32); }
        } else if constexpr (sp == 4) {
            pg8::Gemm g{WSP(bf16, WS_Z), WSP(bf16, WS_WGLU) + (size_t)l * GW * GW, MR, GW, GW}; pg8::StaticOrder S; S.init(MR, GW, F.G, F.bid);
            pg8::EpiGlu E{WSP(bf16, WS_Z), WSP(bf16, WS_MIX), F.a->in[I_GLUB] + l * GW};
            pg8::gemm_phase<pg8::EpiGlu, pg8::StaticOrder, true, true>(F.lds, g, S, E);
        } else if constexpr (sp == 5) {
            pg8::Gemm g{WSP(bf16, WS_MIX), WSP(bf16, WS_WOUT) + (size_t)l * DM * DM, MR, DM, DM}; pg8::StaticOrder S; S.init(MR, DM, F.G, F.bid);
            pg8::EpiRes E{WSP(float, WS_H), mvec(F, l, 0, 2), 6 * DM};
            pg8::gemm_phase<pg8::EpiRes, pg8::StaticOrder, true, true>(F.lds, g, S, E);
        } else if constexpr (sp == 6) {
            phase_ln(F, F.a->in[I_LN1G] + l * DM, F.a->in[I_LN1B] + l * DM, l, 3, false, MR);
        } else if constexpr (sp == 7) {
            pg8::Gemm g{WSP(bf16, WS_HMOD), WSP(bf16, WS_WUP) + (size_t)l * FF2 * DM, MR, FF2, DM}; pg8::StaticOrder S; S.init(MR, FF2, F.G, F.bid);
            pg8::EpiStore E{WSP(bf16, WS_GV), FF2};
            pg8::gemm_phase<pg8::EpiStore, pg8::StaticOrder, true, true>(F.lds, g, S, E);
        } else if constexpr (sp == 8) {
            ffn_act_oracle(F, l, MR);
        } else if constexpr (sp == 9) {
            pg8::Gemm g{WSP(bf16, WS_ACT), WSP(bf16, WS_WDN) + (size_t)l * DM * FF, MR, DM, FF}; pg8::StaticOrder S; S.init(MR, DM, F.G, F.bid);
            pg8::EpiRes E{WSP(float, WS_H), mvec(F, l, 0, 5), 6 * DM};
            pg8::gemm_phase<pg8::EpiRes, pg8::StaticOrder, true, true>(F.lds, g, S, E);
        } else {
            constexpr bool fin = (l == DEPTH - 1);
            phase_ln(F, F.a->in[I_LN2G] + l * DM, F.a->in[I_LN2B] + l * DM, fin ? l : l + 1, 0, fin, MR);
        }
    }
}
template <int PH, int HI>
__device__ __forceinline__ void run_range(LAS unsigned char* ldsp) {
    run_phase<PH>(ldsp);
    if constexpr (PH + 1 < HI) { if constexpr (PH == 0) cg::this_grid().sync(); else grid_bar(); run_range<PH + 1, HI>(ldsp); }
}
template <int LO, int HI>
__global__ void __launch_bounds__(NTHREADS, 2) mk_fwd(Args args) {
    extern __shared__ __attribute__((aligned(16))) unsigned char lds[];
    if constexpr (HI - LO > 1) {
        volatile LAS unsigned* st = (volatile LAS unsigned*)((LAS unsigned char*)lds + LDS_ST_OFF);
        if (threadIdx.x == 0) { st[0] = 0u; st[1] = 0u; }
        __syncthreads();
        (void)xcd_barrier_post((unsigned*)((const __attribute__((address_space(4))) Args*)__builtin_amdgcn_kernarg_segment_ptr())->ws + CW_BAR, st);
    }
    run_range<LO, HI>((LAS unsigned char*)lds);
}

#ifndef MK_ONE_LAUNCH
#define MK_ONE_LAUNCH 1
#endif
template <int PH> static void launch_phases(const Args& a, int grid, hipStream_t stream) {
    hipFuncSetAttribute((const void*)mk_fwd<PH, PH + 1>, hipFuncAttributeMaxDynamicSharedMemorySize, LDS_BYTES);
    hipLaunchKernelGGL((mk_fwd<PH, PH + 1>), dim3(grid), dim3(NTHREADS), LDS_BYTES, stream, a);
    if constexpr (PH + 1 < N_PHASES) launch_phases<PH + 1>(a, grid, stream);
}

extern "C" void kernel_launch(void* const* d_in, const int* in_sizes, int n_in, void* d_out, int out_size, void* d_ws, size_t ws_size, hipStream_t stream) {
    static int grid = 0;
    if (grid == 0) {
        if (n_in != N_IN || out_size != ML * DM || ws_size < WS_END) { fprintf(stderr, "kernel_launch: unexpected shapes n_in %d out %d ws %zu (need %zu)\n", n_in, out_size, ws_size, (size_t)WS_END); grid = -1; return; }
        int dev = 0, cus = 0;
        (void)hipGetDevice(&dev); (void)hipDeviceGetAttribute(&cus, hipDeviceAttributeMultiprocessorCount, dev);
#if MK_ONE_LAUNCH
        int per_cu = 0;
        if (hipFuncSetAttribute((const void*)mk_fwd<0, N_PHASES>, hipFuncAttributeMaxDynamicSharedMemorySize, LDS_BYTES) != hipSuccess) { fprintf(stderr, "hipFuncSetAttribute failed\n"); grid = -1; return; }
        (void)hipOccupancyMaxActiveBlocksPerMultiprocessor(&per_cu, (const void*)mk_fwd<0, N_PHASES>, NTHREADS, LDS_BYTES);
        (void)hipGetLastError();
        fprintf(stderr, "kernel_launch: cus %d per_cu %d\n", cus, per_cu);
        if (per_cu < 1) { grid = -1; return; }
#endif
        grid = cus;
    }
    if (grid < 0) return;
    (void)hipMemsetAsync((char*)d_ws + WS_CTL, 0, 65536, stream);
    Args a{};
    for (int i = 0; i < N_IN; ++i) a.in[i] = (const float*)d_in[i];
    a.out = (float*)d_out; a.ws = (unsigned char*)d_ws;
#if MK_ONE_LAUNCH
    void* kargs[] = {&a};
    hipError_t e = hipLaunchCooperativeKernel((const void*)mk_fwd<0, N_PHASES>, dim3(grid), dim3(NTHREADS), kargs, LDS_BYTES, stream);
    if (e != hipSuccess) fprintf(stderr, "cooperative launch failed: %s\n", hipGetErrorString(e));
#else
    launch_phases<0>(a, grid, stream);
#endif
}
```

Before: 3.074 ms.

## Split context rows into split-K slab GEMMs, dynamic job queues, LDS-staged S5 kernels

The output and down projections now run only over latent rows with the fused residual epilogue. The context rows get separate split-K GEMMs that write fp32 partial slabs, and these are summed with the gate inside the following layer-norm pass. Two grid barriers are dropped because the split GEMM phases do not depend on each other. The state, chunk and output job loops now take work from an atomic queue instead of a static stride, the S5 output kernel stages its Toeplitz tables in LDS, and the FFN activation is replaced. These changes aim to improve load balance and cut sync and tail cost, but add slab traffic and atomics, and they rely on correct ordering after the removed barriers.

```diff
diff --git a/kernel.hip b/kernel.hip
--- a/kernel.hip
+++ b/kernel.hip
@@ -15,8 +15,8 @@
 __host__ __device__ __forceinline__ void stage_rc(int b, int& R, int& C) { const int st = b / 1024, sb = b % 1024, swz = sb ^ (((sb >> 9) & 1) << 5); R = (st >> 1) * 16 + swz / 64; C = (st & 1) * 32 + (swz % 64) / 2; }
 __host__ __device__ __forceinline__ int perm32(int rho) { const int n = rho >> 4, i = rho & 15; return 8 * (i >> 2) + 4 * n + (i & 3); }
 
-struct Unit { int pm, pn; };
-struct Gemm { const bf16_t* A; const bf16_t* Bt; int M, N, K; };
+struct Unit { int pm, pn, kofs; };
+struct Gemm { const bf16_t* A; const bf16_t* Bt; int M, N, K, lda, ldb; };
 
 struct StaticOrder {
     int nM, nN, nwg, G, c;
@@ -25,7 +25,7 @@
         const long L = (long)i * G + c; if (L >= nwg) return false;
         int wgid = (int)L; { const int q = nwg / NXCD, r = nwg % NXCD, xcd = wgid % NXCD, off = wgid / NXCD; wgid = (xcd < r ? xcd * (q + 1) : r * (q + 1) + (xcd - r) * q) + off; }
         const int nig = WGM * nN, gid = wgid / nig, fm = gid * WGM, gsz = (nM - fm) < WGM ? (nM - fm) : WGM;
-        u.pm = fm + ((wgid % nig) % gsz); u.pn = (wgid % nig) / gsz; return true;
+        u.pm = fm + ((wgid % nig) % gsz); u.pn = (wgid % nig) / gsz; u.kofs = 0; return true;
     }
     __device__ __forceinline__ void a_ready(const Unit&) const {}
     __device__ __forceinline__ void done(const Unit&) const {}
@@ -41,10 +41,10 @@
     unsigned voffA[2], voffB[2];
 #pragma unroll
     for (int i = 0; i < 2; ++i) { int R, C; stage_rc(tid * 16 + i * 8192, R, C); const int Rb = Epi::PERM ? ((R & ~31) + perm32(R & 31)) : R;
-        voffA[i] = (unsigned)(R * K + C) * 2u; voffB[i] = (unsigned)(Rb * K + C) * 2u; }
+        voffA[i] = (unsigned)(R * g.lda + C) * 2u; voffB[i] = (unsigned)(Rb * g.ldb + C) * 2u; }
     const size_t kstep = (size_t)(BK * 2);
-    const size_t hstep = (size_t)HALF * K * 2;
-    const size_t tstep = 2 * hstep;
+    const size_t hstepA = (size_t)HALF * g.lda * 2, hstepB = (size_t)HALF * g.ldb * 2;
+    const size_t tstepA = 2 * hstepA, tstepB = 2 * hstepB;
     const unsigned ldsw = (unsigned)wid * 1024u;
     const int aoff = lds_byte(wr * 64 + fr, fq * 8), boff = lds_byte(wc * 32 + fr, fq * 8);
 #define PG8_SA(b, h) (((b) * 2 + (h)) * HTB)
@@ -71,24 +71,24 @@
 #pragma unroll
                 for (int n = 0; n < 2; ++n) acc[a][b][m][n] = (f32x4){0.f, 0.f, 0.f, 0.f};
     bf16x8 At[4][2], B0[2][2], B1[2][2];
-    const char* cA = (const char*)g.A + (size_t)cur.pm * tstep; const char* cB = (const char*)g.Bt + (size_t)cur.pn * tstep;
+    const char* cA = (const char*)g.A + (size_t)cur.pm * tstepA + (size_t)cur.kofs * 2; const char* cB = (const char*)g.Bt + (size_t)cur.pn * tstepB + (size_t)cur.kofs * 2;
     S.a_ready(cur);
     if constexpr (SP2) {
-        PG8_STAGE(PG8_SB(0, 0), cB, voffB); PG8_STAGE(PG8_SB(0, 1), cB + hstep, voffB); PG8_STAGE(PG8_SA(0, 0), cA, voffA); PG8_STAGE(PG8_SA(0, 1), cA + hstep, voffA);
+        PG8_STAGE(PG8_SB(0, 0), cB, voffB); PG8_STAGE(PG8_SB(0, 1), cB + hstepB, voffB); PG8_STAGE(PG8_SA(0, 0), cA, voffA); PG8_STAGE(PG8_SA(0, 1), cA + hstepA, voffA);
         if (wr == 1) PG8_BAR;
         PG8_WAIT_V(2); PG8_BAR;
-        PG8_STAGE(PG8_SB(1, 0), cB + kstep, voffB); PG8_STAGE(PG8_SA(1, 0), cA + kstep, voffA); PG8_STAGE(PG8_SB(1, 1), cB + hstep + kstep, voffB);
+        PG8_STAGE(PG8_SB(1, 0), cB + kstep, voffB); PG8_STAGE(PG8_SA(1, 0), cA + kstep, voffA); PG8_STAGE(PG8_SB(1, 1), cB + hstepB + kstep, voffB);
         PG8_WAIT_V(6); PG8_BAR;
     } else {
-        PG8_STAGE(PG8_SB(0, 0), cB, voffB); PG8_STAGE(PG8_SA(0, 0), cA, voffA); PG8_STAGE(PG8_SB(0, 1), cB + hstep, voffB); PG8_STAGE(PG8_SA(0, 1), cA + hstep, voffA);
+        PG8_STAGE(PG8_SB(0, 0), cB, voffB); PG8_STAGE(PG8_SA(0, 0), cA, voffA); PG8_STAGE(PG8_SB(0, 1), cB + hstepB, voffB); PG8_STAGE(PG8_SA(0, 1), cA + hstepA, voffA);
         if (wr == 1) PG8_BAR;
         PG8_WAIT_V(4); PG8_BAR;
-        PG8_STAGE(PG8_SB(1, 0), cB + kstep, voffB); PG8_STAGE(PG8_SA(1, 0), cA + kstep, voffA); PG8_STAGE(PG8_SB(1, 1), cB + hstep + kstep, voffB);
+        PG8_STAGE(PG8_SB(1, 0), cB + kstep, voffB); PG8_STAGE(PG8_SA(1, 0), cA + kstep, voffA); PG8_STAGE(PG8_SB(1, 1), cB + hstepB + kstep, voffB);
         PG8_WAIT_V(6); PG8_BAR;
     }
     for (;;) {
         const bool has_next = S.next(ui + 1, nxt);
-        const char* nA = has_next ? (const char*)g.A + (size_t)nxt.pm * tstep : cA; const char* nB = has_next ? (const char*)g.Bt + (size_t)nxt.pn * tstep : cB;
+        const char* nA = has_next ? (const char*)g.A + (size_t)nxt.pm * tstepA + (size_t)nxt.kofs * 2 : cA; const char* nB = has_next ? (const char*)g.Bt + (size_t)nxt.pn * tstepB + (size_t)nxt.kofs * 2 : cB;
         for (int t = 0; t < nt; t += 2) {
             const bool last = (t == nt - 2);
             const char* a1 = cA + (size_t)(t + 1) * kstep;
@@ -96,30 +96,30 @@
             const char* a3 = a2 + kstep; const char* b3 = b2 + kstep;
             if (last && has_next) S.a_ready(nxt);
             if constexpr (SP2) {
-            PG8_LDB(B0, 0, 0); PG8_LDB(B1, 0, 1); PG8_SCHED; PG8_LDA(At, 0, 0); PG8_STAGE(PG8_SA(1, 1), a1 + hstep, voffA);
+            PG8_LDB(B0, 0, 0); PG8_LDB(B1, 0, 1); PG8_SCHED; PG8_LDA(At, 0, 0); PG8_STAGE(PG8_SA(1, 1), a1 + hstepA, voffA);
             PG8_WAIT_V(8); PG8_WAIT_L(0); PG8_BAR; PG8_MMA(0, 0, At, B0); PG8_MMA(0, 1, At, B1); PG8_BAR; PG8_SCHED;
-            PG8_LDA(At, 0, 1); PG8_STAGE(PG8_SB(0, 0), b2, voffB); PG8_STAGE(PG8_SB(0, 1), b2 + hstep, voffB); PG8_STAGE(PG8_SA(0, 0), a2, voffA);
+            PG8_LDA(At, 0, 1); PG8_STAGE(PG8_SB(0, 0), b2, voffB); PG8_STAGE(PG8_SB(0, 1), b2 + hstepB, voffB); PG8_STAGE(PG8_SA(0, 0), a2, voffA);
             PG8_WAIT_V(8); PG8_WAIT_L(0); PG8_BAR; PG8_MMA(1, 0, At, B0); PG8_MMA(1, 1, At, B1); PG8_BAR; PG8_SCHED;
-            PG8_LDB(B0, 1, 0); PG8_LDB(B1, 1, 1); PG8_SCHED; PG8_LDA(At, 1, 0); PG8_STAGE(PG8_SA(0, 1), a2 + hstep, voffA);
+            PG8_LDB(B0, 1, 0); PG8_LDB(B1, 1, 1); PG8_SCHED; PG8_LDA(At, 1, 0); PG8_STAGE(PG8_SA(0, 1), a2 + hstepA, voffA);
             PG8_WAIT_V(8); PG8_WAIT_L(0); PG8_BAR; PG8_MMA(0, 0, At, B0); PG8_MMA(0, 1, At, B1); PG8_BAR; PG8_SCHED;
-            PG8_LDA(At, 1, 1); PG8_STAGE(PG8_SB(1, 0), b3, voffB); PG8_STAGE(PG8_SB(1, 1), b3 + hstep, voffB); PG8_STAGE(PG8_SA(1, 0), a3, voffA);
+            PG8_LDA(At, 1, 1); PG8_STAGE(PG8_SB(1, 0), b3, voffB); PG8_STAGE(PG8_SB(1, 1), b3 + hstepB, voffB); PG8_STAGE(PG8_SA(1, 0), a3, voffA);
             PG8_WAIT_V(8); PG8_WAIT_L(0); PG8_BAR; PG8_MMA(1, 0, At, B0); PG8_MMA(1, 1, At, B1); PG8_BAR; PG8_SCHED;
             } else {
-            PG8_LDB(B0, 0, 0); PG8_SCHED; PG8_LDA(At, 0, 0); PG8_STAGE(PG8_SA(1, 1), a1 + hstep, voffA);
+            PG8_LDB(B0, 0, 0); PG8_SCHED; PG8_LDA(At, 0, 0); PG8_STAGE(PG8_SA(1, 1), a1 + hstepA, voffA);
             PG8_WAIT_L(8); PG8_BAR; PG8_WAIT_L(0); PG8_MMA(0, 0, At, B0); PG8_BAR; PG8_SCHED;
             PG8_LDB(B1, 0, 1); PG8_STAGE(PG8_SB(0, 0), b2, voffB);
             PG8_BAR; PG8_WAIT_L(0); PG8_MMA(0, 1, At, B1); PG8_BAR;
             PG8_LDA(At, 0, 1); PG8_STAGE(PG8_SA(0, 0), a2, voffA);
             PG8_BAR; PG8_WAIT_L(0); PG8_MMA(1, 0, At, B0); PG8_BAR; PG8_SCHED;
-            PG8_STAGE(PG8_SB(0, 1), b2 + hstep, voffB);
+            PG8_STAGE(PG8_SB(0, 1), b2 + hstepB, voffB);
             PG8_WAIT_V(6); PG8_BAR; PG8_MMA(1, 1, At, B1); PG8_BAR;
-            PG8_LDB(B0, 1, 0); PG8_SCHED; PG8_LDA(At, 1, 0); PG8_STAGE(PG8_SA(0, 1), a2 + hstep, voffA);
+            PG8_LDB(B0, 1, 0); PG8_SCHED; PG8_LDA(At, 1, 0); PG8_STAGE(PG8_SA(0, 1), a2 + hstepA, voffA);
             PG8_WAIT_L(8); PG8_BAR; PG8_WAIT_L(0); PG8_MMA(0, 0, At, B0); PG8_BAR; PG8_SCHED;
             PG8_LDB(B1, 1, 1); PG8_STAGE(PG8_SB(1, 0), b3, voffB);
             PG8_BAR; PG8_WAIT_L(0); PG8_MMA(0, 1, At, B1); PG8_BAR;
             PG8_LDA(At, 1, 1); PG8_STAGE(PG8_SA(1, 0), a3, voffA);
             PG8_BAR; PG8_WAIT_L(0); PG8_MMA(1, 0, At, B0); PG8_BAR; PG8_SCHED;
-            PG8_STAGE(PG8_SB(1, 1), b3 + hstep, voffB);
+            PG8_STAGE(PG8_SB(1, 1), b3 + hstepB, voffB);
             PG8_WAIT_V(6); PG8_BAR; PG8_MMA(1, 1, At, B1); PG8_BAR;
             }
         }
@@ -191,6 +191,7 @@
 constexpr size_t WS_MIX = 358 * MiB;
 constexpr size_t WS_Z = 392 * MiB;
 constexpr size_t WS_Y5 = 401 * MiB;
+constexpr size_t WS_SLAB = 418 * MiB;
 constexpr size_t WS_XC = 418 * MiB;
 constexpr size_t WS_YD = 452 * MiB;
 constexpr size_t WS_GV = 486 * MiB;
@@ -317,6 +318,32 @@
                         const f32x4 hv = *(const f32x4*)p; *(f32x4*)p = hv * ALPHA + g4 * acc[ai][bj][m][n]; } }
     }
 };
+struct SplitOrder {
+    int nN, KS, KSL, pm0, nwg, G, c;
+    __host__ __device__ void init(int N, int KS_, int KSL_, int pm0_, int G_, int c_) { nN = N / BM; KS = KS_; KSL = KSL_; pm0 = pm0_; nwg = 2 * nN * KS; G = G_; c = c_; }
+    __host__ __device__ bool next(int i, Unit& u) const {
+        const long L = (long)i * G + c; if (L >= nwg) return false;
+        const int ks = (int)L / (2 * nN), r = (int)L % (2 * nN); u.pm = pm0 + (r & 1); u.pn = r >> 1; u.kofs = ks * KSL; return true;
+    }
+    __device__ __forceinline__ void a_ready(const Unit&) const {}
+    __device__ __forceinline__ void done(const Unit&) const {}
+};
+struct EpiSlab {
+    static constexpr bool PERM = false, AFTER_DRAIN = false;
+    float* S; int KSL, pm0;
+    __device__ __forceinline__ void operator()(const f32x4 (&acc)[2][2][4][2], const Unit& u, int wr, int wc, int fr, int fq) const {
+        const int row0 = (u.pm - pm0) * BM + wr * 64 + fr, col0 = u.pn * BM + wc * 32 + 4 * fq;
+        float* base = S + (size_t)(u.kofs / KSL) * MC * DM;
+#pragma unroll
+        for (int ai = 0; ai < 2; ++ai)
+#pragma unroll
+            for (int m = 0; m < 4; ++m) { float* rowp = base + (size_t)(row0 + ai * HALF + m * 16) * DM + col0;
+#pragma unroll
+                for (int bj = 0; bj < 2; ++bj)
+#pragma unroll
+                    for (int n = 0; n < 2; ++n) *(f32x4*)(rowp + bj * HALF + n * 16) = acc[ai][bj][m][n]; }
+    }
+};
 }
 
 struct Args { const float* in[N_IN]; float* out; unsigned char* ws; };
@@ -396,10 +423,26 @@
 __device__ __forceinline__ int row_var(int row) { return row < SEQL ? 0 : (row < ML ? 1 : 2); }
 
 template <bool DO_LN>
-__device__ __forceinline__ void row_pass(Frame& F, const float* srcrow, const float* g, const float* b, float* dstrow, bf16* modrow, const float* shift, const float* scale) {
+__device__ __forceinline__ void row_pass(Frame& F, const float* srcrow, const float* g, const float* b, float* dstrow, bf16* modrow, const float* shift, const float* scale,
+                                         const float* slab = nullptr, int nslab = 0, const float* gatev = nullptr) {
+    int lo = F.lane * 4; asm volatile("" : "+v"(lo));
     f32x4 v[8];
 #pragma unroll
-    for (int j = 0; j < 8; ++j) v[j] = *(const f32x4*)(srcrow + j * 256 + F.lane * 4);
+    for (int j = 0; j < 8; ++j) v[j] = *(const f32x4*)(srcrow + lo + j * 256);
+    if (slab) {
+#pragma unroll 1
+        for (int jj = 0; jj < 8; jj += 2) {
+            f32x4 a0 = {0.f, 0.f, 0.f, 0.f}, a1 = a0;
+            const float* sp = slab + lo + jj * 256;
+#pragma unroll 1
+            for (int k = 0; k < nslab; ++k) { a0 += *(const f32x4*)(sp); a1 += *(const f32x4*)(sp + 256); sp += (size_t)MC * DM; }
+            const f32x4 g0 = *(const f32x4*)(gatev + lo + jj * 256), g1 = *(const f32x4*)(gatev + lo + jj * 256 + 256);
+            if (jj == 0) { v[0] = v[0] * ALPHA + g0 * a0; v[1] = v[1] * ALPHA + g1 * a1; }
+            else if (jj == 2) { v[2] = v[2] * ALPHA + g0 * a0; v[3] = v[3] * ALPHA + g1 * a1; }
+            else if (jj == 4) { v[4] = v[4] * ALPHA + g0 * a0; v[5] = v[5] * ALPHA + g1 * a1; }
+            else { v[6] = v[6] * ALPHA + g0 * a0; v[7] = v[7] * ALPHA + g1 * a1; }
+        }
+    }
     if (DO_LN) {
         float s = 0.f;
 #pragma unroll
@@ -409,17 +452,17 @@
         for (int j = 0; j < 8; ++j) { v[j] = v[j] - mean; s2 += (v[j][0] * v[j][0] + v[j][1] * v[j][1]) + (v[j][2] * v[j][2] + v[j][3] * v[j][3]); }
         const float rstd = 1.f / sqrtf(wave_sum(s2) * (1.f / DM) + LN_EPS);
 #pragma unroll
-        for (int j = 0; j < 8; ++j) { const f32x4 gg = *(const f32x4*)(g + j * 256 + F.lane * 4), bb = *(const f32x4*)(b + j * 256 + F.lane * 4); v[j] = v[j] * rstd * gg + bb; }
+        for (int j = 0; j < 8; ++j) { const f32x4 gg = *(const f32x4*)(g + lo + j * 256), bb = *(const f32x4*)(b + lo + j * 256); v[j] = v[j] * rstd * gg + bb; }
     }
     if (dstrow) {
 #pragma unroll
-        for (int j = 0; j < 8; ++j) *(f32x4*)(dstrow + j * 256 + F.lane * 4) = v[j];
+        for (int j = 0; j < 8; ++j) *(f32x4*)(dstrow + lo + j * 256) = v[j];
     }
     if (modrow) {
 #pragma unroll
-        for (int j = 0; j < 8; ++j) { const f32x4 sh = *(const f32x4*)(shift + j * 256 + F.lane * 4), sc = *(const f32x4*)(scale + j * 256 + F.lane * 4);
+        for (int j = 0; j < 8; ++j) { const f32x4 sh = *(const f32x4*)(shift + lo + j * 256), sc = *(const f32x4*)(scale + lo + j * 256);
             const f32x4 o = v[j] * (sc + 1.f) + sh; v2u w; w.x = pk2(o[0], o[1]); w.y = pk2(o[2], o[3]);
-            *(v2u*)(modrow + j * 256 + F.lane * 4) = w; }
+            *(v2u*)(modrow + lo + j * 256) = w; }
     }
 }
 __device__ __forceinline__ void phase_pro_c(Frame& F) {
@@ -430,13 +473,14 @@
         row_pass<false>(F, src, nullptr, nullptr, WSP(float, WS_H) + (size_t)row * DM, WSP(bf16, WS_HMOD) + (size_t)row * DM, mvec(F, 0, v, 0), mvec(F, 0, v, 1));
     }
 }
-__device__ __forceinline__ void phase_ln(Frame& F, const float* g, const float* b, int ml, int js, bool final_out, int nrows) {
+__device__ __forceinline__ void phase_ln(Frame& F, const float* g, const float* b, int ml, int js, bool final_out, int nrows, int nslab, const float* gate_ctx) {
     const int gw = F.bid * NWAVES + F.wave, NGW = F.G * NWAVES;
     for (int row = gw; row < nrows; row += NGW) {
         const int v = row_var(row);
         float* hrow = WSP(float, WS_H) + (size_t)row * DM;
         if (final_out) row_pass<true>(F, hrow, g, b, F.a->out + (size_t)row * DM, nullptr, nullptr, nullptr);
-        else row_pass<true>(F, hrow, g, b, hrow, WSP(bf16, WS_HMOD) + (size_t)row * DM, mvec(F, ml, v, js), mvec(F, ml, v, js + 1));
+        else if (row < ML) row_pass<true>(F, hrow, g, b, hrow, WSP(bf16, WS_HMOD) + (size_t)row * DM, mvec(F, ml, v, js), mvec(F, ml, v, js + 1));
+        else row_pass<true>(F, hrow, g, b, hrow, WSP(bf16, WS_HMOD) + (size_t)row * DM, mvec(F, ml, v, js), mvec(F, ml, v, js + 1), WSP(float, WS_SLAB) + (size_t)(row - ML) * DM, nslab, gate_ctx);
     }
 }
 
@@ -599,37 +643,44 @@
     const int col = F.lane & 15, kq = F.lane >> 4;
     const int ch = cs * 16 + col; const size_t row0 = (size_t)ch * S5Q;
     const bf16* P = WSP(bf16, WS_P);
+    LAS bf16* KTl = (LAS bf16*)(F.lds);
+    __syncthreads();
+    {
+        const v4u* src0 = (const v4u*)(WSP(bf16, WS_S5KT) + s5_gi(l, 0, g) * 33 * 256);
+        const v4u* src1 = (const v4u*)(WSP(bf16, WS_S5KT) + s5_gi(l, 1, g) * 33 * 256);
+        for (int e = F.tid; e < 33 * 32; e += NTHREADS) { ((LAS v4u*)KTl)[e] = src0[e]; ((LAS v4u*)KTl)[33 * 32 + e] = src1[e]; }
+    }
     bf16x8v U[16], Hf[4], Hb[4];
 #pragma unroll
     for (int ks = 0; ks < 16; ++ks) U[ks] = *(const bf16x8v*)(P + (row0 + 2 * ks + (kq >> 1)) * NIN + PC_S5 + g * 16 + 8 * (kq & 1));
     const bf16* HIN = WSP(bf16, WS_S5HIN);
 #pragma unroll
     for (int k4 = 0; k4 < 4; ++k4) { Hf[k4] = *(const bf16x8v*)(HIN + (((size_t)ch * 2 + 0) * 32 + g) * 128 + k4 * 32 + kq * 8); Hb[k4] = *(const bf16x8v*)(HIN + (((size_t)ch * 2 + 1) * 32 + g) * 128 + k4 * 32 + kq * 8); }
-    const bf16* KTf = WSP(bf16, WS_S5KT) + s5_gi(l, 0, g) * 33 * 256 + col * 16 + 8 * (kq & 1);
-    const bf16* KTb = WSP(bf16, WS_S5KT) + s5_gi(l, 1, g) * 33 * 256 + col * 16 + 8 * (kq & 1);
+    const LAS bf16* KTf = KTl + col * 16 + 8 * (kq & 1);
+    const LAS bf16* KTb = KTl + 33 * 256 + col * 16 + 8 * (kq & 1);
     const bf16* WCf = WSP(bf16, WS_S5WC) + s5_gi(l, 0, g) * 512 * 128 + (size_t)col * 128 + kq * 8;
     const bf16* WCb = WSP(bf16, WS_S5WC) + s5_gi(l, 1, g) * 512 * 128 + (size_t)col * 128 + kq * 8;
     bf16* Z = WSP(bf16, WS_Z);
+    __syncthreads();
 #pragma unroll 1
     for (int tt = 0; tt < 4; ++tt) {
         const int t = F.wave * 4 + tt;
         f32x4 acc = {0.f, 0.f, 0.f, 0.f};
+        bf16x8v Wf[4], Wb[4];
+#pragma unroll
+        for (int k4 = 0; k4 < 4; ++k4) { Wf[k4] = *(const bf16x8v*)(WCf + (size_t)t * 16 * 128 + k4 * 32); Wb[k4] = *(const bf16x8v*)(WCb + (size_t)t * 16 * 128 + k4 * 32); }
 #pragma unroll
         for (int ks = 0; ks < 16; ++ks) {
             const int sidx = 2 * ks + (kq >> 1);
-            if (2 * ks <= t) { int tau = t - sidx; tau = tau < 0 ? -1 : tau; const bf16x8v A = *(const bf16x8v*)(KTf + (tau + 1) * 256); acc = __builtin_amdgcn_mfma_f32_16x16x32_bf16(A, U[ks], acc, 0, 0, 0); }
-            if (2 * ks + 1 >= t) { int tau = sidx - t; tau = tau < 0 ? -1 : tau; const bf16x8v A = *(const bf16x8v*)(KTb + (tau + 1) * 256); acc = __builtin_amdgcn_mfma_f32_16x16x32_bf16(A, U[ks], acc, 0, 0, 0); }
-        }
-#pragma unroll
-        for (int k4 = 0; k4 < 4; ++k4) {
-            const bf16x8v A0 = *(const bf16x8v*)(WCf + (size_t)t * 16 * 128 + k4 * 32); acc = __builtin_amdgcn_mfma_f32_16x16x32_bf16(A0, Hf[k4], acc, 0, 0, 0);
-            const bf16x8v A1 = *(const bf16x8v*)(WCb + (size_t)t * 16 * 128 + k4 * 32); acc = __builtin_amdgcn_mfma_f32_16x16x32_bf16(A1, Hb[k4], acc, 0, 0, 0);
-        }
+            if (2 * ks <= t) { int tau = t - sidx; tau = tau < 0 ? -1 : tau; const bf16x8v A = *(const LAS bf16x8v*)(KTf + (tau + 1) * 256); acc = __builtin_amdgcn_mfma_f32_16x16x32_bf16(A, U[ks], acc, 0, 0, 0); }
+            if (2 * ks + 1 >= t) { int tau = sidx - t; tau = tau < 0 ? -1 : tau; const bf16x8v A = *(const LAS bf16x8v*)(KTb + (tau + 1) * 256); acc = __builtin_amdgcn_mfma_f32_16x16x32_bf16(A, U[ks], acc, 0, 0, 0); }
+        }
+#pragma unroll
+        for (int k4 = 0; k4 < 4; ++k4) { acc = __builtin_amdgcn_mfma_f32_16x16x32_bf16(Wf[k4], Hf[k4], acc, 0, 0, 0); acc = __builtin_amdgcn_mfma_f32_16x16x32_bf16(Wb[k4], Hb[k4], acc, 0, 0, 0); }
         v2u w; w.x = pk2(gelu_tanh(acc[0]), gelu_tanh(acc[1])); w.y = pk2(gelu_tanh(acc[2]), gelu_tanh(acc[3]));
         *(v2u*)(Z + (row0 + t) * GW + g * 16 + 4 * kq) = w;
     }
 }
-
 constexpr int SPITCH = 136;
 constexpr int L_XT = 0, L_B = 256 * SPITCH * 2, L_C = L_B + 128 * SPITCH * 2, L_DTV = L_C + 128 * SPITCH * 2, L_CUM = L_DTV + 4096, L_E = L_CUM + 4096;
 static_assert(L_E + 64 <= LDS_BYTES, "SSD LDS map");
@@ -1087,9 +1138,54 @@
     }
 }
 
-constexpr int PH_PRO_A = 0, PH_PRO_B = 1, PH_PRO_C = 2, PH_L0 = 3, NPH_L = 11, N_PHASES = PH_L0 + DEPTH * NPH_L;
-
-
+constexpr int PH_PRO_A = 0, PH_PRO_B = 1, PH_PRO_C = 2, PH_L0 = 3, NPH_L = 13, N_PHASES = PH_L0 + DEPTH * NPH_L;
+
+
+__device__ __forceinline__ void fma8(float (&a)[8], const float (&w)[8], const v4u g) {
+    a[0] += w[0] * bflo(g.x); a[1] += w[1] * bfhi(g.x); a[2] += w[2] * bflo(g.y); a[3] += w[3] * bfhi(g.y);
+    a[4] += w[4] * bflo(g.z); a[5] += w[5] * bfhi(g.z); a[6] += w[6] * bflo(g.w); a[7] += w[7] * bfhi(g.w);
+}
+__device__ __forceinline__ void ffn_act(Frame& F, int l, bool with_ctx) {
+    const int gt = F.bid * NTHREADS + F.tid, NGT = F.G * NTHREADS;
+    const bf16* GV = WSP(bf16, WS_GV); bf16* ACT = WSP(bf16, WS_ACT);
+    const float* cw = F.a->in[I_FCW] + (size_t)l * 9 * FF; const float* cb = F.a->in[I_FCB] + l * FF;
+    constexpr int FV = FF / 8, SEG = 32;
+    const int nseg_lat = ML / SEG, nseg = nseg_lat + (with_ctx ? MC / SEG : 0);
+    for (int task = gt; task < nseg * FV; task += NGT) {
+        const int fv = task % FV, sg = task / FV, f0 = fv * 8;
+        int row0, lstart, llen; bool has_up, has_dn;
+        if (sg < nseg_lat) { row0 = sg * SEG; lstart = row0 & ~63; llen = 64; const int gr = (row0 >> 6) & 63; has_up = gr > 0; has_dn = gr < 63; }
+        else { row0 = ML + (sg - nseg_lat) * SEG; lstart = ML + ((row0 - ML) & ~(CTXL - 1)); llen = CTXL; has_up = false; has_dn = false; }
+        float w[9][8], bsv[8];
+#pragma unroll
+        for (int k = 0; k < 9; ++k) { const f32x4 a = *(const f32x4*)(cw + k * FF + f0), b = *(const f32x4*)(cw + k * FF + f0 + 4);
+            w[k][0] = a[0]; w[k][1] = a[1]; w[k][2] = a[2]; w[k][3] = a[3]; w[k][4] = b[0]; w[k][5] = b[1]; w[k][6] = b[2]; w[k][7] = b[3]; }
+        { const f32x4 a = *(const f32x4*)(cb + f0), b = *(const f32x4*)(cb + f0 + 4); bsv[0] = a[0]; bsv[1] = a[1]; bsv[2] = a[2]; bsv[3] = a[3]; bsv[4] = b[0]; bsv[5] = b[1]; bsv[6] = b[2]; bsv[7] = b[3]; }
+        const v4u zero = {0u, 0u, 0u, 0u};
+        const bf16* gp = GV + (size_t)row0 * FF2 + f0;
+        const int c0 = row0 - lstart;
+        v4u Lu, Lm, Ld, Mu, Mm, Md, Ru, Rm, Rd;
+        if (c0 > 0) { Lm = *(const v4u*)(gp - (size_t)FF2); Lu = has_up ? *(const v4u*)(gp - (size_t)65 * FF2) : zero; Ld = has_dn ? *(const v4u*)(gp + (size_t)63 * FF2) : zero; } else { Lu = zero; Lm = zero; Ld = zero; }
+        Mm = *(const v4u*)(gp); Mu = has_up ? *(const v4u*)(gp - (size_t)64 * FF2) : zero; Md = has_dn ? *(const v4u*)(gp + (size_t)64 * FF2) : zero;
+#pragma unroll 2
+        for (int i = 0; i < SEG; ++i) {
+            const bf16* gc = gp + (size_t)i * FF2;
+            if (c0 + i + 1 < llen) { Rm = *(const v4u*)(gc + (size_t)FF2); Ru = has_up ? *(const v4u*)(gc - (size_t)63 * FF2) : zero; Rd = has_dn ? *(const v4u*)(gc + (size_t)65 * FF2) : zero; } else { Ru = zero; Rm = zero; Rd = zero; }
+            const v4u vv = *(const v4u*)(gc + FF);
+            float a[8];
+#pragma unroll
+            for (int e = 0; e < 8; ++e) a[e] = bsv[e];
+            fma8(a, w[0], Lu); fma8(a, w[1], Mu); fma8(a, w[2], Ru);
+            fma8(a, w[3], Lm); fma8(a, w[4], Mm); fma8(a, w[5], Rm);
+            fma8(a, w[6], Ld); fma8(a, w[7], Md); fma8(a, w[8], Rd);
+            v4u o;
+            o.x = pk2(gelu_tanh(a[0]) * bflo(vv.x), gelu_tanh(a[1]) * bfhi(vv.x)); o.y = pk2(gelu_tanh(a[2]) * bflo(vv.y), gelu_tanh(a[3]) * bfhi(vv.y));
+            o.z = pk2(gelu_tanh(a[4]) * bflo(vv.z), gelu_tanh(a[5]) * bfhi(vv.z)); o.w = pk2(gelu_tanh(a[6]) * bflo(vv.w), gelu_tanh(a[7]) * bfhi(vv.w));
+            *(v4u*)(ACT + (size_t)(row0 + i) * FF + f0) = o;
+            Lu = Mu; Lm = Mm; Ld = Md; Mu = Ru; Mm = Rm; Md = Rd;
+        }
+    }
+}
 typedef GAS unsigned gu32;
 #define RLX_AGENT __ATOMIC_RELAXED, __HIP_MEMORY_SCOPE_AGENT
 constexpr int CW_BAR = 4096;
@@ -1169,6 +1265,15 @@
     b.st = (volatile LAS unsigned*)((LAS unsigned char*)lds_raw_ + LDS_ST_OFF);
     xcd_barrier(b);
 }
+
+constexpr int CW_QUEUE = 1024;
+__device__ __forceinline__ int next_job(Frame& F, int q) {
+    volatile LAS int* slot = (volatile LAS int*)(F.lds + LDS_BYTES - 128);
+    __syncthreads();
+    if (F.tid == 0) *slot = (int)__hip_atomic_fetch_add((unsigned*)(F.a->ws + WS_CTL) + CW_QUEUE + 64 * q, 1u, __ATOMIC_RELAXED, __HIP_MEMORY_SCOPE_AGENT);
+    __syncthreads();
+    return *slot;
+}
 template <int PH>
 __device__ __forceinline__ void run_phase(LAS unsigned char* ldsp) {
     Frame F;
@@ -1184,49 +1289,76 @@
         constexpr int l = (PH - PH_L0) / NPH_L, sp = (PH - PH_L0) % NPH_L;
         constexpr int MR = (l == DEPTH - 1) ? ML : MT;
         if constexpr (sp == 0) {
-            pg8::Gemm g{WSP(bf16, WS_HMOD), WSP(bf16, WS_WIN) + (size_t)l * NIN * DM, MT, NIN, DM}; pg8::StaticOrder S; S.init(MT, NIN, F.G, F.bid);
+            pg8::Gemm g{WSP(bf16, WS_HMOD), WSP(bf16, WS_WIN) + (size_t)l * NIN * DM, MT, NIN, DM, DM, DM}; pg8::StaticOrder S; S.init(MT, NIN, F.G, F.bid);
             pg8::EpiIn E{WSP(bf16, WS_P), WSP(float, WS_DT)};
             pg8::gemm_phase<pg8::EpiIn, pg8::StaticOrder, true, true>(F.lds, g, S, E);
         } else if constexpr (sp == 1) {
-            for (int j = F.bid; j < 136 + 32 * 17; j += F.G) { if (j < 136) ssd_state_job(F, l, j >> 1, j & 1); else s5_state_job(F, l, (j - 136) % 32, (j - 136) / 32); }
-            constexpr int NCJ = (l == DEPTH - 1) ? 64 : 68;
-            for (int j = F.bid; j < NCJ * 8; j += F.G) { if (j & 1) pool_job(F, l, j >> 3, (j >> 1) & 3); else sg_job(F, l, j >> 3, (j >> 1) & 3); }
+            constexpr int NCJ = (l == DEPTH - 1) ? 64 : 68, N0 = 136, N1 = N0 + NCJ * 8, N2 = N1 + 32 * 17;
+            for (int j = next_job(F, l * 2); j < N2; j = next_job(F, l * 2)) {
+                if (j < N0) ssd_state_job(F, l, j >> 1, j & 1);
+                else if (j < N1) { const int k = j - N0; if (k & 1) pool_job(F, l, k >> 3, (k >> 1) & 3); else sg_job(F, l, k >> 3, (k >> 1) & 3); }
+                else { const int k = j - N1; s5_state_job(F, l, k % 32, k / 32); }
+            }
         } else if constexpr (sp == 2) {
             if (F.bid < 128) ssd_scan(F, F.bid * NTHREADS + F.tid);
             else if (F.bid < 144) s5_scan(F, l, (F.bid - 128) * NTHREADS + F.tid);
         } else if constexpr (sp == 3) {
             constexpr int NSSD = (l == DEPTH - 1) ? 128 : 136, NS5 = 32 * ((l == DEPTH - 1) ? 16 : 17);
-            for (int j = F.bid; j < NSSD + NS5; j += F.G) { if (j < NSSD) ssd_y_job(F, l, j >> 1, j & 1); else s5_out_job(F, l, (j - NSSD) % 32, (j - NSSD) / 32); }
+            for (int j = next_job(F, l * 2 + 1); j < NSSD + NS5; j = next_job(F, l * 2 + 1)) { if (j < NSSD) ssd_y_job(F, l, j >> 1, j & 1); else s5_out_job(F, l, (j - NSSD) % 32, (j - NSSD) / 32); }
         } else if constexpr (sp == 4) {
-            pg8::Gemm g{WSP(bf16, WS_Z), WSP(bf16, WS_WGLU) + (size_t)l * GW * GW, MR, GW, GW}; pg8::StaticOrder S; S.init(MR, GW, F.G, F.bid);
+            pg8::Gemm g{WSP(bf16, WS_Z), WSP(bf16, WS_WGLU) + (size_t)l * GW * GW, MR, GW, GW, GW, GW}; pg8::StaticOrder S; S.init(MR, GW, F.G, F.bid);
             pg8::EpiGlu E{WSP(bf16, WS_Z), WSP(bf16, WS_MIX), F.a->in[I_GLUB] + l * GW};
             pg8::gemm_phase<pg8::EpiGlu, pg8::StaticOrder, true, true>(F.lds, g, S, E);
         } else if constexpr (sp == 5) {
-            pg8::Gemm g{WSP(bf16, WS_MIX), WSP(bf16, WS_WOUT) + (size_t)l * DM * DM, MR, DM, DM}; pg8::StaticOrder S; S.init(MR, DM, F.G, F.bid);
+            pg8::Gemm g{WSP(bf16, WS_MIX), WSP(bf16, WS_WOUT) + (size_t)l * DM * DM, ML, DM, DM, DM, DM}; pg8::StaticOrder S; S.init(ML, DM, F.G, F.bid);
             pg8::EpiRes E{WSP(float, WS_H), mvec(F, l, 0, 2), 6 * DM};
             pg8::gemm_phase<pg8::EpiRes, pg8::StaticOrder, true, true>(F.lds, g, S, E);
         } else if constexpr (sp == 6) {
-            phase_ln(F, F.a->in[I_LN1G] + l * DM, F.a->in[I_LN1B] + l * DM, l, 3, false, MR);
+            if constexpr (MR > ML) {
+                pg8::Gemm g2{WSP(bf16, WS_MIX), WSP(bf16, WS_WOUT) + (size_t)l * DM * DM, MC, DM, 512, DM, DM}; pg8::SplitOrder S2; S2.init(DM, 4, 512, ML / 256, F.G, F.bid);
+                pg8::EpiSlab E2{WSP(float, WS_SLAB), 512, ML / 256};
+                pg8::gemm_phase<pg8::EpiSlab, pg8::SplitOrder, true, true>(F.lds, g2, S2, E2);
+            }
         } else if constexpr (sp == 7) {
-            pg8::Gemm g{WSP(bf16, WS_HMOD), WSP(bf16, WS_WUP) + (size_t)l * FF2 * DM, MR, FF2, DM}; pg8::StaticOrder S; S.init(MR, FF2, F.G, F.bid);
+            phase_ln(F, F.a->in[I_LN1G] + l * DM, F.a->in[I_LN1B] + l * DM, l, 3, false, MR, 4, mvec(F, l, 2, 2));
+        } else if constexpr (sp == 8) {
+            pg8::Gemm g{WSP(bf16, WS_HMOD), WSP(bf16, WS_WUP) + (size_t)l * FF2 * DM, MR, FF2, DM, DM, DM}; pg8::StaticOrder S; S.init(MR, FF2, F.G, F.bid);
             pg8::EpiStore E{WSP(bf16, WS_GV), FF2};
             pg8::gemm_phase<pg8::EpiStore, pg8::StaticOrder, true, true>(F.lds, g, S, E);
-        } else if constexpr (sp == 8) {
-            ffn_act_oracle(F, l, MR);
         } else if constexpr (sp == 9) {
-            pg8::Gemm g{WSP(bf16, WS_ACT), WSP(bf16, WS_WDN) + (size_t)l * DM * FF, MR, DM, FF}; pg8::StaticOrder S; S.init(MR, DM, F.G, F.bid);
+            ffn_act(F, l, l != DEPTH - 1);
+        } else if constexpr (sp == 10) {
+            pg8::Gemm g{WSP(bf16, WS_ACT), WSP(bf16, WS_WDN) + (size_t)l * DM * FF, ML, DM, FF, FF, FF}; pg8::StaticOrder S; S.init(ML, DM, F.G, F.bid);
             pg8::EpiRes E{WSP(float, WS_H), mvec(F, l, 0, 5), 6 * DM};
             pg8::gemm_phase<pg8::EpiRes, pg8::StaticOrder, true, true>(F.lds, g, S, E);
+        } else if constexpr (sp == 11) {
+            if constexpr (MR > ML) {
+                pg8::Gemm g2{WSP(bf16, WS_ACT), WSP(bf16, WS_WDN) + (size_t)l * DM * FF, MC, DM, 512, FF, FF}; pg8::SplitOrder S2; S2.init(DM, 11, 512, ML / 256, F.G, F.bid);
+                pg8::EpiSlab E2{WSP(float, WS_SLAB), 512, ML / 256};
+                pg8::gemm_phase<pg8::EpiSlab, pg8::SplitOrder, true, true>(F.lds, g2, S2, E2);
+            }
         } else {
             constexpr bool fin = (l == DEPTH - 1);
-            phase_ln(F, F.a->in[I_LN2G] + l * DM, F.a->in[I_LN2B] + l * DM, fin ? l : l + 1, 0, fin, MR);
+            phase_ln(F, F.a->in[I_LN2G] + l * DM, F.a->in[I_LN2B] + l * DM, fin ? l : l + 1, 0, fin, MR, 11, mvec(F, l, 2, 5));
         }
     }
 }
 template <int PH, int HI>
 __device__ __forceinline__ void run_range(LAS unsigned char* ldsp) {
     run_phase<PH>(ldsp);
-    if constexpr (PH + 1 < HI) { if constexpr (PH == 0) cg::this_grid().sync(); else grid_bar(); run_range<PH + 1, HI>(ldsp); }
+#if defined(PROBE_DUP)
+    {
+        constexpr int sp_ = PH >= PH_L0 ? (PH - PH_L0) % NPH_L : -1;
+        constexpr bool dup = (PROBE_DUP == 1 && PH == PH_PRO_A) || (PROBE_DUP == 2 && (sp_ == 1 || sp_ == 2 || sp_ == 3)) || (PROBE_DUP == 3 && (sp_ == 9 || PH == PH_PRO_C)) || (PROBE_DUP == 4 && sp_ == 0) || (PROBE_DUP == 5 && sp_ == 8) || (PROBE_DUP == 6 && sp_ == 1) || (PROBE_DUP == 7 && sp_ == 2) || (PROBE_DUP == 8 && sp_ == 3) || (PROBE_DUP == 9 && sp_ == 4);
+        if constexpr (dup) { grid_bar(); run_phase<PH>(ldsp); }
+    }
+#endif
+    if constexpr (PH + 1 < HI) {
+        constexpr int spb = PH >= PH_L0 ? (PH - PH_L0) % NPH_L : -1;
+        if constexpr (PH == 0) cg::this_grid().sync();
+        else if constexpr (spb != 5 && spb != 10) grid_bar();
+        run_range<PH + 1, HI>(ldsp);
+    }
 }
 template <int LO, int HI>
 __global__ void __launch_bounds__(NTHREADS, 2) mk_fwd(Args args) {
```

After: 2.607 ms. 1.18x faster.
